# Kernel tuning notes

Hardware: AMD Instinct MI355X
Metric: run time of the kernel (lower is better)

Reference implementation:

```python
"""One inference step of a 4-layer hybrid decoder trunk, run for a prompt group and a
sample group that share every parameter array.

Layer pattern: even layers run HGRN2 (gated linear recurrence with state expansion) and
multi-head latent attention (MLA) as parallel head groups behind one combined input
projection and one output projection; odd layers run GLA (gated linear attention with a
low-rank gate). Every layer is followed by a squared-ReLU MLP. Pre-RMSNorm before every
sub-layer, plain residual adds, one final RMSNorm.

Inputs:
  x_prompt   (BATCH, SEQ, D_MODEL)          positions 0..SEQ-1
  x_sample   (DEC_BATCH, DEC_SEQ, D_MODEL)  positions PAST_LEN..PAST_LEN+DEC_SEQ-1
  cache_mla  (N_EVEN, N_PHYS_PAGES, PAGE_SIZE, LAT_DIM)  paged MLA rows [normed c_kv | roped k_pe]
  state_hgrn (N_EVEN, DEC_BATCH, HG_HEADS, HG_KDIM, HG_VDIM)
  state_gla  (N_ODD, DEC_BATCH, GLA_HEADS, GLA_HK, GLA_HV)
  page_table (DEC_BATCH, PAST_LEN // PAGE_SIZE) int32, logical page -> physical page
  followed by the weights.
Returns the tuple
  (y_prompt          (BATCH, SEQ, D_MODEL),
   y_sample          (DEC_BATCH, DEC_SEQ, D_MODEL),
   mla_rows_prompt   (N_EVEN, BATCH, SEQ, LAT_DIM),
   mla_rows_sample   (N_EVEN, DEC_BATCH, DEC_SEQ, LAT_DIM),
   hgrn_state_prompt (N_EVEN, BATCH, HG_HEADS, HG_KDIM, HG_VDIM),
   hgrn_state_sample (N_EVEN, DEC_BATCH, HG_HEADS, HG_KDIM, HG_VDIM),
   gla_state_prompt  (N_ODD, BATCH, GLA_HEADS, GLA_HK, GLA_HV),
   gla_state_sample  (N_ODD, DEC_BATCH, GLA_HEADS, GLA_HK, GLA_HV))
"""
import jax, jax.numpy as jnp
from jax import lax
import numpy as np

D_MODEL = 1024
BATCH = 8
SEQ = 2048
DEPTH = 4
DEC_BATCH = 32
DEC_SEQ = 8
PAST_LEN = 16384
PAGE_SIZE = 128

N_EVEN = (DEPTH + 1) // 2
N_ODD = DEPTH // 2
HG_HEADS = 4
HG_KDIM = 128
HG_VDIM = D_MODEL // 2 // HG_HEADS
HG_QDIM = HG_HEADS * HG_KDIM
HG_WIDTH = HG_HEADS * HG_VDIM
MLA_HEADS = 4
QK_NOPE = 128
QK_ROPE = 64
V_HEAD = 128
Q_LORA = 384
KV_LORA = 256
LAT_DIM = KV_LORA + QK_ROPE
MLA_WIDTH = MLA_HEADS * V_HEAD
MLA_SCALE = (QK_NOPE + QK_ROPE) ** -0.5
ROPE_THETA = 10000.0
Q_BLOCK = 128
NEG_BIG = -1e30
TINY = 1e-30
GLA_HEADS = 4
GLA_KEY = D_MODEL // 2
GLA_VAL = D_MODEL
GLA_HK = GLA_KEY // GLA_HEADS
GLA_HV = GLA_VAL // GLA_HEADS
GATE_RANK = 16
GATE_TAU = 16.0
D_FF = 4 * D_MODEL
CHUNK = 64
EPS = 1e-6

EVEN_SPLIT = [HG_QDIM, HG_QDIM, HG_WIDTH, HG_WIDTH, Q_LORA, KV_LORA, QK_ROPE]
EVEN_COLS = sum(EVEN_SPLIT)
ODD_SPLIT = [GLA_KEY, GLA_KEY, GLA_VAL, GLA_VAL, GATE_RANK]
ODD_COLS = sum(ODD_SPLIT)


def _split(x, sizes):
    idx = np.cumsum(sizes)[:-1].tolist()
    return jnp.split(x, idx, axis=-1)


def rmsnorm(x, w):
    xf = x.astype(jnp.float32)
    y = xf * lax.rsqrt(jnp.mean(xf * xf, axis=-1, keepdims=True) + EPS)
    return (y * w.astype(jnp.float32)).astype(x.dtype)


def rope(x, pos):
    half = x.shape[-1] // 2
    inv = ROPE_THETA ** (-jnp.arange(half, dtype=jnp.float32) / half)
    ang = pos.astype(jnp.float32)[:, None] * inv[None, :]
    cos = jnp.cos(ang)[:, None, :]
    sin = jnp.sin(ang)[:, None, :]
    x1 = x[..., :half].astype(jnp.float32)
    x2 = x[..., half:].astype(jnp.float32)
    return jnp.concatenate([x1 * cos - x2 * sin, x1 * sin + x2 * cos], axis=-1).astype(x.dtype)


def gated_linear_scan(q, k, v, log_f, s0):
    '''Per-token recurrence S_t = diag(exp(log_f_t)) S_{t-1} + k_t^T v_t, o_t = q_t S_t,
    evaluated chunkwise (exact per-token causality inside each chunk).
    q, k, log_f: (B, T, H, K); v: (B, T, H, V); s0: (B, H, K, V).'''
    B, T, H, K = q.shape
    V = v.shape[-1]
    L = min(CHUNK, T)
    n = -(-T // L)
    pad = n * L - T

    def blocks(a):
        a = jnp.pad(a.astype(jnp.float32), ((0, 0), (0, pad), (0, 0), (0, 0)))
        return a.reshape(B, n, L, H, a.shape[-1]).transpose(1, 0, 3, 2, 4)

    qc, kc, vc, gc = blocks(q), blocks(k), blocks(v), blocks(log_f)
    causal = jnp.tril(jnp.ones((L, L), dtype=bool))[:, :, None]

    def step(S, inp):
        qb, kb, vb, gb = inp
        b = jnp.cumsum(gb, axis=2)
        o_inter = jnp.einsum('bhtk,bhkv->bhtv', qb * jnp.exp(b), S)
        diff = b[:, :, :, None, :] - b[:, :, None, :, :]
        decay = jnp.where(causal, jnp.exp(jnp.minimum(diff, 0.0)), 0.0)
        scores = jnp.sum(qb[:, :, :, None, :] * decay * kb[:, :, None, :, :], axis=-1)
        o = o_inter + jnp.einsum('bhts,bhsv->bhtv', scores, vb)
        b_last = b[:, :, -1, :]
        k_dec = kb * jnp.exp(b_last[:, :, None, :] - b)
        S_new = jnp.exp(b_last)[..., None] * S + jnp.einsum('bhsk,bhsv->bhkv', k_dec, vb)
        return S_new, o

    S, o = lax.scan(step, s0.astype(jnp.float32), (qc, kc, vc, gc))
    o = o.transpose(1, 0, 3, 2, 4).reshape(B, n * L, H, V)[:, :T]
    return o.astype(v.dtype), S.astype(s0.dtype)


def hgrn2_mixer(q_raw, f_raw, i_raw, g_raw, lb, norm_w, s0):
    B, T, _ = q_raw.shape
    shp_k = (B, T, HG_HEADS, HG_KDIM)
    z = f_raw.reshape(shp_k).astype(jnp.float32)
    lbh = lb.reshape(HG_HEADS, HG_KDIM).astype(jnp.float32)
    f = lbh + (1.0 - lbh) * jax.nn.sigmoid(z)
    log_f = jnp.log(jnp.maximum(f, TINY))
    k = (1.0 - lbh) * jax.nn.sigmoid(-z)
    q = jax.nn.silu(q_raw.reshape(shp_k)) * (HG_KDIM ** -0.5)
    v = i_raw.reshape(B, T, HG_HEADS, HG_VDIM)
    o, s_new = gated_linear_scan(q, k, v, log_f, s0)
    o = rmsnorm(o, norm_w) * jax.nn.silu(g_raw.reshape(B, T, HG_HEADS, HG_VDIM))
    return o.reshape(B, T, HG_WIDTH), s_new


def mla_attend(q_lat, q_pe, lat, q_pos, k_pos):
    c_kv = lat[..., :KV_LORA]
    k_pe = lat[..., KV_LORA:]
    s = (jnp.einsum('bqhc,bkc->bhqk', q_lat, c_kv, preferred_element_type=jnp.float32)
         + jnp.einsum('bqhr,bkr->bhqk', q_pe, k_pe, preferred_element_type=jnp.float32)) * MLA_SCALE
    s = jnp.where(k_pos[None, :] <= q_pos[:, None], s, NEG_BIG)
    p = jax.nn.softmax(s, axis=-1)
    return jnp.einsum('bhqk,bkc->bqhc', p.astype(lat.dtype), c_kv)


def mla_mixer(c_q, c_kv_raw, k_r, pos, past_lat, q_norm_w, w_uq, kv_norm_w, w_uk, w_uv):
    B, T, _ = c_q.shape
    q = (rmsnorm(c_q, q_norm_w) @ w_uq).reshape(B, T, MLA_HEADS, QK_NOPE + QK_ROPE)
    q_nope = q[..., :QK_NOPE]
    q_pe = rope(q[..., QK_NOPE:], pos)
    c_kv = rmsnorm(c_kv_raw, kv_norm_w)
    k_pe = rope(k_r[:, :, None, :], pos)[:, :, 0, :]
    rows = jnp.concatenate([c_kv, k_pe], axis=-1)
    q_lat = jnp.einsum('bthn,hcn->bthc', q_nope, w_uk)
    if past_lat is None:
        blk = min(Q_BLOCK, T)
        nb = T // blk

        def blockwise(a):
            return a.reshape(B, nb, blk, *a.shape[2:]).swapaxes(0, 1)

        out = lax.map(lambda qs: mla_attend(qs[0], qs[1], rows, qs[2], pos),
                      (blockwise(q_lat), blockwise(q_pe), pos.reshape(nb, blk)))
        out = out.swapaxes(0, 1).reshape(B, T, MLA_HEADS, KV_LORA)
    else:
        lat = jnp.concatenate([past_lat, rows], axis=1)
        k_pos = jnp.arange(lat.shape[1])
        out = mla_attend(q_lat, q_pe, lat, pos, k_pos)
    o = jnp.einsum('bthc,hcv->bthv', out, w_uv)
    return o.reshape(B, T, MLA_WIDTH), rows


def even_mixer(h, pos, past_lat, s0, lb, w_in, hg_norm_w, q_norm_w, w_uq, kv_norm_w, w_uk, w_uv, w_out):
    hq, hf, hi, hg, cq, ckv, kr = _split(h @ w_in, EVEN_SPLIT)
    o_a, s_new = hgrn2_mixer(hq, hf, hi, hg, lb, hg_norm_w, s0)
    o_b, rows = mla_mixer(cq, ckv, kr, pos, past_lat, q_norm_w, w_uq, kv_norm_w, w_uk, w_uv)
    return jnp.concatenate([o_a, o_b], axis=-1) @ w_out, rows, s_new


def gla_mixer(h, s0, w_in, w_a2, b_a, norm_w, w_out):
    B, T, _ = h.shape
    q, k, v, r, a1 = _split(h @ w_in, ODD_SPLIT)
    log_a = jax.nn.log_sigmoid((a1 @ w_a2 + b_a).astype(jnp.float32)) / GATE_TAU
    shp_k = (B, T, GLA_HEADS, GLA_HK)
    o, s_new = gated_linear_scan(q.reshape(shp_k) * (GLA_HK ** -0.5), k.reshape(shp_k),
                                 v.reshape(B, T, GLA_HEADS, GLA_HV), log_a.reshape(shp_k), s0)
    o = rmsnorm(o, norm_w) * jax.nn.silu(r.reshape(B, T, GLA_HEADS, GLA_HV))
    return o.reshape(B, T, GLA_VAL) @ w_out, s_new


def sq_relu_mlp(h, w_up, w_down):
    a = jax.nn.relu(h @ w_up)
    return (a * a) @ w_down


def setup_inputs(seed: int = 0) -> dict:
    key = jax.random.key(seed)
    ks = jax.random.split(key, 25)
    f32 = jnp.float32

    def nrm(k, shape, scale):
        return jax.random.normal(k, shape, f32) * scale

    def gain(k, shape):
        return 1.0 + 0.02 * jax.random.normal(k, shape, f32)

    n_pages = PAST_LEN // PAGE_SIZE
    n_used = DEC_BATCH * n_pages
    n_phys = -(-n_used * 5 // 4)
    page_table = jax.random.permutation(ks[5], n_phys)[:n_used].reshape(DEC_BATCH, n_pages).astype(jnp.int32)
    return {
        'x_prompt': nrm(ks[0], (BATCH, SEQ, D_MODEL), 1.0),
        'x_sample': nrm(ks[1], (DEC_BATCH, DEC_SEQ, D_MODEL), 1.0),
        'cache_mla': nrm(ks[2], (N_EVEN, n_phys, PAGE_SIZE, LAT_DIM), 1.0),
        'state_hgrn': nrm(ks[3], (N_EVEN, DEC_BATCH, HG_HEADS, HG_KDIM, HG_VDIM), 0.5),
        'state_gla': nrm(ks[4], (N_ODD, DEC_BATCH, GLA_HEADS, GLA_HK, GLA_HV), 0.5),
        'page_table': page_table,
        'norm_mix': gain(ks[6], (DEPTH, D_MODEL)),
        'norm_mlp': gain(ks[7], (DEPTH, D_MODEL)),
        'norm_final': gain(ks[8], (D_MODEL,)),
        'w_in_even': nrm(ks[9], (N_EVEN, D_MODEL, EVEN_COLS), D_MODEL ** -0.5),
        'lower_bounds': nrm(ks[10], (N_EVEN, HG_QDIM), 0.5),
        'hgrn_norm': gain(ks[11], (N_EVEN, HG_VDIM)),
        'q_norm': gain(ks[12], (N_EVEN, Q_LORA)),
        'w_uq': nrm(ks[13], (N_EVEN, Q_LORA, MLA_HEADS * (QK_NOPE + QK_ROPE)), Q_LORA ** -0.5),
        'kv_norm': gain(ks[14], (N_EVEN, KV_LORA)),
        'w_uk': nrm(ks[15], (N_EVEN, MLA_HEADS, KV_LORA, QK_NOPE), QK_NOPE ** -0.5),
        'w_uv': nrm(ks[16], (N_EVEN, MLA_HEADS, KV_LORA, V_HEAD), KV_LORA ** -0.5),
        'w_out_even': nrm(ks[17], (N_EVEN, HG_WIDTH + MLA_WIDTH, D_MODEL), (HG_WIDTH + MLA_WIDTH) ** -0.5),
        'w_in_odd': nrm(ks[18], (N_ODD, D_MODEL, ODD_COLS), D_MODEL ** -0.5),
        'w_alpha2': nrm(ks[19], (N_ODD, GATE_RANK, GLA_KEY), GATE_RANK ** -0.5),
        'b_alpha': nrm(ks[20], (N_ODD, GLA_KEY), 0.01),
        'gla_norm': gain(ks[21], (N_ODD, GLA_HV)),
        'w_out_odd': nrm(ks[22], (N_ODD, GLA_VAL, D_MODEL), GLA_VAL ** -0.5),
        'w_up': nrm(ks[23], (DEPTH, D_MODEL, D_FF), D_MODEL ** -0.5),
        'w_down': nrm(ks[24], (DEPTH, D_FF, D_MODEL), D_FF ** -0.5),
    }


def reference(x_prompt, x_sample, cache_mla, state_hgrn, state_gla, page_table, norm_mix, norm_mlp,
              norm_final, w_in_even, lower_bounds, hgrn_norm, q_norm, w_uq, kv_norm, w_uk, w_uv,
              w_out_even, w_in_odd, w_alpha2, b_alpha, gla_norm, w_out_odd, w_up, w_down):
    B, T, _ = x_prompt.shape
    Bd, Td, _ = x_sample.shape
    n_pages = page_table.shape[1]
    past_len = n_pages * PAGE_SIZE
    pos_p = jnp.arange(T)
    pos_s = past_len + jnp.arange(Td)
    p_lb = jax.nn.softmax(lower_bounds.astype(jnp.float32), axis=0)
    lbs = jnp.cumsum(p_lb, axis=0) - p_lb[0]
    zero_hg = jnp.zeros((B, HG_HEADS, HG_KDIM, HG_VDIM), x_prompt.dtype)
    zero_gla = jnp.zeros((B, GLA_HEADS, GLA_HK, GLA_HV), x_prompt.dtype)

    xp, xs = x_prompt, x_sample
    mla_p, mla_s, hg_p, hg_s, gla_p, gla_s = [], [], [], [], [], []
    for layer in range(DEPTH):
        hp = rmsnorm(xp, norm_mix[layer])
        hs = rmsnorm(xs, norm_mix[layer])
        if layer % 2 == 0:
            e = layer // 2
            past = cache_mla[e][page_table].reshape(Bd, past_len, LAT_DIM)
            wts = (lbs[e], w_in_even[e], hgrn_norm[e], q_norm[e], w_uq[e], kv_norm[e],
                   w_uk[e], w_uv[e], w_out_even[e])
            dp, rows_p, sp = even_mixer(hp, pos_p, None, zero_hg, *wts)
            ds, rows_s, ss = even_mixer(hs, pos_s, past, state_hgrn[e], *wts)
            mla_p.append(rows_p)
            mla_s.append(rows_s)
            hg_p.append(sp)
            hg_s.append(ss)
        else:
            o = layer // 2
            wts = (w_in_odd[o], w_alpha2[o], b_alpha[o], gla_norm[o], w_out_odd[o])
            dp, sp = gla_mixer(hp, zero_gla, *wts)
            ds, ss = gla_mixer(hs, state_gla[o], *wts)
            gla_p.append(sp)
            gla_s.append(ss)
        xp = xp + dp
        xs = xs + ds
        xp = xp + sq_relu_mlp(rmsnorm(xp, norm_mlp[layer]), w_up[layer], w_down[layer])
        xs = xs + sq_relu_mlp(rmsnorm(xs, norm_mlp[layer]), w_up[layer], w_down[layer])

    y_prompt = rmsnorm(xp, norm_final)
    y_sample = rmsnorm(xs, norm_final)
    return (y_prompt, y_sample, jnp.stack(mla_p), jnp.stack(mla_s), jnp.stack(hg_p),
            jnp.stack(hg_s), jnp.stack(gla_p), jnp.stack(gla_s))
```

## Files before the change

### kernel.hip

```cpp
#include <hip/hip_runtime.h>
#include <cstdio>
#include <cstdint>
#define MK_ONE_LAUNCH 1
#ifndef MK_REPEAT
#define MK_REPEAT 0
#endif
#define MK_PROBE_PART 7
namespace mk {
#define LAS __attribute__((address_space(3)))
typedef unsigned short bf16_t;
typedef short bf16x8 __attribute__((ext_vector_type(8)));
typedef short s16x4 __attribute__((ext_vector_type(4)));
typedef float f32x4 __attribute__((ext_vector_type(4)));
typedef unsigned u32x4 __attribute__((ext_vector_type(4)));
typedef unsigned u32x2 __attribute__((ext_vector_type(2)));

constexpr int D = 1024, NP = 16384, NS = 256, NTOK = NP + NS, SEQ = 2048, DSEQ = 8, PAST = 16384, PAGE = 128, NPAGES = 128, NPHYS = 5120;
constexpr int FF = 4096, LAT = 320, QL_LD = 1280, NE1 = 2816, NQ2 = 1280, KOE = 1536, NO1 = 3584;
constexpr int NSPLIT = 16, NSE = 2 * NSPLIT;
constexpr float EPS = 1e-6f;
constexpr float QSCALE = 0.07216878364870322f * 1.4426950408889634f;

constexpr size_t MiB = 1u << 20;
constexpr size_t WS_CTL = 0, CTL_BYTES = 2 * MiB;
constexpr size_t WS_WINE = 2 * MiB;
constexpr size_t WS_WQ2 = WS_WINE + 2ull * NE1 * 1024 * 2;
constexpr size_t WS_WOUTE = WS_WQ2 + 2ull * NQ2 * 384 * 2;
constexpr size_t WS_WINO = WS_WOUTE + 2ull * 1024 * KOE * 2;
constexpr size_t WS_WOUTO = WS_WINO + 2ull * NO1 * 1024 * 2;
constexpr size_t WS_WUP = WS_WOUTO + 2ull * 1024 * 1024 * 2;
constexpr size_t WS_WDOWN = WS_WUP + 4ull * FF * 1024 * 2;
constexpr size_t WS_LBS = WS_WDOWN + 4ull * FF * 1024 * 2;
constexpr size_t WS_ROPE = WS_LBS + 4096;
constexpr size_t WS_X = (WS_ROPE + 2056ull * 64 * 4 + 4095) & ~(size_t)4095;
constexpr size_t WS_XB = WS_X + (size_t)NTOK * D * 4;
constexpr size_t WS_SSQ = WS_XB + (size_t)NTOK * D * 2;
constexpr size_t WS_QH = WS_SSQ + (size_t)NTOK * 16 * 4;
constexpr size_t WS_KK = WS_QH + (size_t)NTOK * 512 * 2;
constexpr size_t WS_LOGF = WS_KK + (size_t)NTOK * 512 * 2;
constexpr size_t WS_V = WS_LOGF + (size_t)NTOK * 512 * 4;
constexpr size_t WS_G = WS_V + (size_t)NTOK * 1024 * 2;
constexpr size_t WS_CKV = WS_G + (size_t)NTOK * 1024 * 2;
constexpr size_t WS_KR = WS_CKV + (size_t)NTOK * 256 * 4;
constexpr size_t WS_CQ = WS_KR + (size_t)NTOK * 64 * 4;
constexpr size_t WS_SSQCQ = WS_CQ + (size_t)NTOK * 384 * 2;
constexpr size_t WS_KVL = WS_SSQCQ + (size_t)NTOK * 16 * 4;
constexpr size_t WS_QL = WS_KVL + (size_t)NTOK * LAT * 2;
constexpr size_t WS_OA = WS_QL + (size_t)NTOK * QL_LD * 2;
constexpr size_t WS_FFB = WS_OA + (size_t)NTOK * KOE * 2;
constexpr size_t WS_PO = WS_FFB + (size_t)NTOK * FF * 2;
constexpr size_t WS_PML = WS_PO + 32ull * NSE * 32 * 256 * 4;
constexpr size_t WS_SEGH = WS_PML + 32ull * NSE * 32 * 2 * 4;
constexpr size_t WS_SEGD = WS_SEGH + 32ull * 8 * 128 * 256 * 4;
constexpr size_t WS_END = WS_SEGD + 32ull * 8 * 128 * 4;
constexpr int CW_BAR = 4096;
constexpr int CW_QUEUE = 16384;

constexpr int RING_BYTES = 131072, PRO_BYTES = 8 * 17408  , SCL_OFF = PRO_BYTES  , MISC_OFF = SCL_OFF + 2048, LDS_BYTES = MISC_OFF + 2048;

__device__ __forceinline__ unsigned cvt_pk_bf16(float lo, float hi) { unsigned r; asm volatile("v_cvt_pk_bf16_f32 %0, %1, %2" : "=v"(r) : "v"(lo), "v"(hi)); return r; }
__device__ __forceinline__ float bf2f(bf16_t b) { return __uint_as_float(((unsigned)b) << 16); }
__device__ __forceinline__ float bflo(unsigned w) { return __uint_as_float(w << 16); }
__device__ __forceinline__ float bfhi(unsigned w) { return __uint_as_float(w & 0xffff0000u); }
__device__ __forceinline__ float fexp2(float x) { return __builtin_amdgcn_exp2f(x); }
__device__ __forceinline__ float fexp(float x) { return __builtin_amdgcn_exp2f(x * 1.4426950408889634f); }
__device__ __forceinline__ float frcp(float x) { return __builtin_amdgcn_rcpf(x); }
__device__ __forceinline__ float sigm(float x) { return frcp(1.f + fexp(-x)); }
__device__ __forceinline__ float wave_sum(float v) {
#pragma unroll
    for (int o = 1; o < 64; o <<= 1) v += __shfl_xor(v, o);
    return v;
}
__device__ __forceinline__ int rope_idx(int row) { return row < NP ? (row & (SEQ - 1)) : SEQ + ((row - NP) & (DSEQ - 1)); }

#define XB_TMO      128
#define XB_XCNT(j)  (256  + 64 * (j))
#define XB_XSUB(j)  (1280 + 64 * (j))
#define XB_XGEN(j)  (2304 + 64 * (j))
#define XB_TOP      3328
#define XB_TOPGEN   3392
#define XCD_BAR_WORDS 3456
#define XB_SPIN_CAP (1u << 18)
__device__ __forceinline__ unsigned xb_ld(unsigned* p)              { return __hip_atomic_load(p, __ATOMIC_RELAXED, __HIP_MEMORY_SCOPE_AGENT); }
__device__ __forceinline__ unsigned xb_add(unsigned* p, unsigned v) { return __hip_atomic_fetch_add(p, v, __ATOMIC_RELAXED, __HIP_MEMORY_SCOPE_AGENT); }
__device__ __forceinline__ unsigned xb_xcc_id() { return (unsigned)__builtin_amdgcn_s_getreg((3 << 11) | 20) & 0xFu; }
#define XB_SPIN(cond, bar) do { unsigned _sp = 0; while (cond) { __builtin_amdgcn_s_sleep(1); \
    if ((++_sp & 255u) == 0u) { if (xb_ld(&(bar)[XB_TMO])) break; if (_sp > XB_SPIN_CAP) { atomicAdd(&(bar)[XB_TMO], 1u); break; } } } } while (0)
struct XcdBarrier { unsigned* bar; unsigned x; volatile LAS unsigned* st; };
__device__ __forceinline__ XcdBarrier xcd_barrier_post(unsigned* bar, volatile LAS unsigned* st) {
    XcdBarrier b; b.bar = bar; b.x = xb_xcc_id(); b.st = st;
    if (threadIdx.x == 0) (void)xb_add(&bar[XB_XCNT(b.x)], 1u);
    return b;
}
__device__ __forceinline__ void xcd_barrier_complete(unsigned* bar, unsigned x, unsigned& nloc, unsigned& nx) {
    const unsigned G = gridDim.x * gridDim.y * gridDim.z;
    unsigned sum, cnt, mine, sp = 0u;
    for (;;) {
        sum = 0u; cnt = 0u; mine = 0u;
#pragma unroll
        for (unsigned j = 0; j < 16; ++j) { const unsigned c = xb_ld(&bar[XB_XCNT(j)]); sum += c; cnt += (c > 0u) ? 1u : 0u; mine = (j == x) ? c : mine; }
        if (sum == G) break;
        __builtin_amdgcn_s_sleep(1);
        if ((++sp & 255u) == 0u) { if (xb_ld(&bar[XB_TMO])) break; if (sp > XB_SPIN_CAP) { atomicAdd(&bar[XB_TMO], 1u); break; } }
    }
    nloc = mine > 0u ? mine : 1u; nx = cnt > 0u ? cnt : 1u;
}
__device__ __forceinline__ void xcd_barrier(const XcdBarrier& b) {
    asm volatile("s_waitcnt vmcnt(0)" ::: "memory");
    __syncthreads();
    if (threadIdx.x == 0) {
        unsigned* bar = b.bar;
        __builtin_amdgcn_s_waitcnt(0);
        unsigned nloc = b.st[0], nx = b.st[1];
        if (nloc == 0u) { xcd_barrier_complete(bar, b.x, nloc, nx); b.st[0] = nloc; b.st[1] = nx; }
        const unsigned old = xb_add(&bar[XB_XSUB(b.x)], 1u);
        const unsigned gen = old / nloc;
        if (old + 1u == (gen + 1u) * nloc) {
            __builtin_amdgcn_fence(__ATOMIC_RELEASE, "agent");
            asm volatile("s_waitcnt vmcnt(0)" ::: "memory");
            const unsigned og = xb_add(&bar[XB_TOP], 1u);
            const unsigned tg = og / nx;
            if (og + 1u == (tg + 1u) * nx) xb_add(&bar[XB_TOPGEN], 1u);
            else XB_SPIN(xb_ld(&bar[XB_TOPGEN]) == tg, bar);
            __builtin_amdgcn_fence(__ATOMIC_ACQUIRE, "agent");
            xb_add(&bar[XB_XGEN(b.x)], 1u);
            asm volatile("s_waitcnt vmcnt(0)" ::: "memory");
        } else {
            XB_SPIN(xb_ld(&bar[XB_XGEN(b.x)]) == gen, bar);
            __builtin_amdgcn_fence(__ATOMIC_ACQUIRE, "agent");
            asm volatile("s_waitcnt vmcnt(0)" ::: "memory");
        }
    }
    __syncthreads();
}

constexpr int BM = 256, BK = 64, HALF = 128, HTB = HALF * BK * 2, NXCD = 8, WGM = 8;
__host__ __device__ __forceinline__ int lds_byte(int r, int c) { const int st = (r >> 4) * 2 + (c >> 5), rr = r & 15, cc = c & 31, ob = rr * 64 + cc * 2; return st * 1024 + (ob ^ (((ob >> 9) & 1) << 5)); }
__host__ __device__ __forceinline__ void stage_rc(int b, int& R, int& C) { const int st = b / 1024, sb = b % 1024, swz = sb ^ (((sb >> 9) & 1) << 5); R = (st >> 1) * 16 + swz / 64; C = (st & 1) * 32 + (swz % 64) / 2; }
__host__ __device__ __forceinline__ int perm32(int rho) { const int n = rho >> 4, i = rho & 15; return 8 * (i >> 2) + 4 * n + (i & 3); }
struct Unit { int pm, pn, idx; };
struct Gemm { const bf16_t* A; const bf16_t* Bt; int lda, ldb, M, N, K; };
struct RowScale { const float* part; int stride, np4; float inv_n; };
struct StaticOrder {
    int nM, nN, nwg, G, c;
    __device__ void init(int M, int N, int G_, int c_) { nM = M / BM; nN = N / BM; nwg = nM * nN; G = G_; c = c_; }
    __device__ bool next(int i, Unit& u) const {
        const long L = (long)i * G + c; if (L >= nwg) return false;
        int wgid = (int)L; { const int q = nwg / NXCD, r = nwg % NXCD, xcd = wgid % NXCD, off = wgid / NXCD; wgid = (xcd < r ? xcd * (q + 1) : r * (q + 1) + (xcd - r) * q) + off; }
        const int nig = WGM * nN, gid = wgid / nig, fm = gid * WGM, gsz = (nM - fm) < WGM ? (nM - fm) : WGM;
        u.pm = fm + ((wgid % nig) % gsz); u.pn = (wgid % nig) / gsz; u.idx = i; return true;
    }
};
template <bool SCALE>
__device__ __forceinline__ void rs_fill(LAS unsigned char* ldsbase, const RowScale& rs, const Unit& u, int tid) {
    if constexpr (SCALE) {
        if (tid < 256) {
            const f32x4* p = (const f32x4*)(rs.part + (size_t)(u.pm * BM + tid) * rs.stride); float s = 0.f;
            for (int j = 0; j < rs.np4; ++j) { const f32x4 v = p[j]; s += (v[0] + v[1]) + (v[2] + v[3]); }
            ((LAS float*)(ldsbase + SCL_OFF))[(u.idx & 1) * 256 + tid] = rsqrtf(s * rs.inv_n + EPS);
        }
    }
}
template <class Epi, bool SCALE>
__device__ __forceinline__ void gemm_phase(LAS unsigned char* lds, const Gemm g, const StaticOrder& S, const Epi& E, const RowScale rs) {
    int tid = threadIdx.x; asm volatile("" : "+v"(tid));
    const int wid = __builtin_amdgcn_readfirstlane(tid >> 6), lane = tid & 63, wr = wid >> 2, wc = wid & 3, fr = lane & 15, fq = lane >> 4;
    const int K = g.K, nt = K / BK;
    unsigned voffA[2], voffB[2];
#pragma unroll
    for (int i = 0; i < 2; ++i) { int R, C; stage_rc(tid * 16 + i * 8192, R, C); const int Rb = (R & ~31) + perm32(R & 31);
        voffA[i] = (unsigned)(R * g.lda + C) * 2u; voffB[i] = (unsigned)(Rb * g.ldb + C) * 2u; }
    const size_t kstep = (size_t)(BK * 2);
    const size_t hstepA = (size_t)HALF * g.lda * 2, hstepB = (size_t)HALF * g.ldb * 2;
    const size_t tstepA = 2 * hstepA, tstepB = 2 * hstepB;
    const unsigned ldsw = (unsigned)wid * 1024u;
    const int aoff = lds_byte(wr * 64 + fr, fq * 8), boff = lds_byte(wc * 32 + fr, fq * 8);
#define PG8_SA(b, h) (((b) * 2 + (h)) * HTB)
#define PG8_SB(b, h) ((4 + (b) * 2 + (h)) * HTB)
#define PG8_STAGE(bufoff, gbase, voff) do { _Pragma("unroll") for (int _i = 0; _i < 2; ++_i) \
        __builtin_amdgcn_global_load_lds((const unsigned*)((const char*)(gbase) + (voff)[_i]), (LAS unsigned*)(lds + (bufoff) + ldsw + _i * 8192), 16, 0, 0); } while (0)
#define PG8_LDA(dst, b, h) do { _Pragma("unroll") for (int m = 0; m < 4; ++m) _Pragma("unroll") for (int k = 0; k < 2; ++k) dst[m][k] = *(const LAS bf16x8*)(lds + PG8_SA(b, h) + aoff + m * 2048 + k * 1024); } while (0)
#define PG8_LDB(dst, b, h) do { _Pragma("unroll") for (int n = 0; n < 2; ++n) _Pragma("unroll") for (int k = 0; k < 2; ++k) dst[n][k] = *(const LAS bf16x8*)(lds + PG8_SB(b, h) + boff + n * 2048 + k * 1024); } while (0)
#define PG8_MMA(ai, bj, At, Bt) do { __builtin_amdgcn_s_setprio(1); _Pragma("unroll") for (int m = 0; m < 4; ++m) _Pragma("unroll") for (int n = 0; n < 2; ++n) _Pragma("unroll") for (int k = 0; k < 2; ++k) \
        acc[ai][bj][m][n] = __builtin_amdgcn_mfma_f32_16x16x32_bf16(Bt[n][k], At[m][k], acc[ai][bj][m][n], 0, 0, 0); __builtin_amdgcn_s_setprio(0); } while (0)
#define PG8_WAIT_V(n) asm volatile("s_waitcnt vmcnt(" #n ")" ::: "memory")
#define PG8_WAIT_L(n) asm volatile("s_waitcnt lgkmcnt(" #n ")" ::: "memory")
#define PG8_BAR __builtin_amdgcn_s_barrier()
#define PG8_SCHED __builtin_amdgcn_sched_barrier(0)
    Unit cur, nxt; int ui = 0;
    if (!S.next(0, cur)) return;
    f32x4 acc[2][2][4][2];
#pragma unroll
    for (int a = 0; a < 2; ++a)
#pragma unroll
        for (int b = 0; b < 2; ++b)
#pragma unroll
            for (int m = 0; m < 4; ++m)
#pragma unroll
                for (int n = 0; n < 2; ++n) acc[a][b][m][n] = (f32x4){0.f, 0.f, 0.f, 0.f};
    bf16x8 At[4][2], B0[2][2], B1[2][2];
    const char* cA = (const char*)g.A + (size_t)cur.pm * tstepA; const char* cB = (const char*)g.Bt + (size_t)cur.pn * tstepB;
    rs_fill<SCALE>(lds, rs, cur, tid);
    PG8_STAGE(PG8_SB(0, 0), cB, voffB); PG8_STAGE(PG8_SB(0, 1), cB + hstepB, voffB); PG8_STAGE(PG8_SA(0, 0), cA, voffA); PG8_STAGE(PG8_SA(0, 1), cA + hstepA, voffA);
    if (wr == 1) PG8_BAR;
    PG8_WAIT_V(2); PG8_BAR;
    PG8_STAGE(PG8_SB(1, 0), cB + kstep, voffB); PG8_STAGE(PG8_SA(1, 0), cA + kstep, voffA); PG8_STAGE(PG8_SB(1, 1), cB + hstepB + kstep, voffB);
    PG8_WAIT_V(6); PG8_BAR;
    for (;;) {
        const bool has_next = S.next(ui + 1, nxt);
        const char* nA = has_next ? (const char*)g.A + (size_t)nxt.pm * tstepA : cA; const char* nB = has_next ? (const char*)g.Bt + (size_t)nxt.pn * tstepB : cB;
#pragma unroll 1
        for (int t = 0; t < nt; t += 2) {
            const bool last = (t == nt - 2);
            const char* a1 = cA + (size_t)(t + 1) * kstep;
            const char* a2 = last ? nA : cA + (size_t)(t + 2) * kstep; const char* b2 = last ? nB : cB + (size_t)(t + 2) * kstep;
            const char* a3 = a2 + kstep; const char* b3 = b2 + kstep;
            if (last && has_next) rs_fill<SCALE>(lds, rs, nxt, tid);
            PG8_LDB(B0, 0, 0); PG8_LDB(B1, 0, 1); PG8_SCHED; PG8_LDA(At, 0, 0); PG8_STAGE(PG8_SA(1, 1), a1 + hstepA, voffA);
            PG8_WAIT_V(8); PG8_WAIT_L(0); PG8_BAR; PG8_MMA(0, 0, At, B0); PG8_MMA(0, 1, At, B1); PG8_BAR; PG8_SCHED;
            PG8_LDA(At, 0, 1); PG8_STAGE(PG8_SB(0, 0), b2, voffB); PG8_STAGE(PG8_SB(0, 1), b2 + hstepB, voffB); PG8_STAGE(PG8_SA(0, 0), a2, voffA);
            PG8_WAIT_V(8); PG8_WAIT_L(0); PG8_BAR; PG8_MMA(1, 0, At, B0); PG8_MMA(1, 1, At, B1); PG8_BAR; PG8_SCHED;
            PG8_LDB(B0, 1, 0); PG8_LDB(B1, 1, 1); PG8_SCHED; PG8_LDA(At, 1, 0); PG8_STAGE(PG8_SA(0, 1), a2 + hstepA, voffA);
            PG8_WAIT_V(8); PG8_WAIT_L(0); PG8_BAR; PG8_MMA(0, 0, At, B0); PG8_MMA(0, 1, At, B1); PG8_BAR; PG8_SCHED;
            PG8_LDA(At, 1, 1); PG8_STAGE(PG8_SB(1, 0), b3, voffB); PG8_STAGE(PG8_SB(1, 1), b3 + hstepB, voffB); PG8_STAGE(PG8_SA(1, 0), a3, voffA);
            PG8_WAIT_V(8); PG8_WAIT_L(0); PG8_BAR; PG8_MMA(1, 0, At, B0); PG8_MMA(1, 1, At, B1); PG8_BAR; PG8_SCHED;
        }
        if (wr == 0) PG8_BAR;
        { int fr_ = fr, fq_ = fq; asm volatile("" : "+v"(fr_), "+v"(fq_));
          E(acc, cur, wr, wc, fr_, fq_, (const LAS float*)(lds + SCL_OFF) + (cur.idx & 1) * 256); }
        if (!has_next) break;
#pragma unroll
        for (int a = 0; a < 2; ++a)
#pragma unroll
            for (int b = 0; b < 2; ++b)
#pragma unroll
                for (int m = 0; m < 4; ++m)
#pragma unroll
                    for (int n = 0; n < 2; ++n) acc[a][b][m][n] = (f32x4){0.f, 0.f, 0.f, 0.f};
        cur = nxt; cA = nA; cB = nB; ++ui;
        if (wr == 1) PG8_BAR;
    }
    PG8_WAIT_V(0);
    PG8_BAR;
#undef PG8_SA
#undef PG8_SB
#undef PG8_STAGE
#undef PG8_LDA
#undef PG8_LDB
#undef PG8_MMA
#undef PG8_WAIT_V
#undef PG8_WAIT_L
#undef PG8_BAR
#undef PG8_SCHED
}

#define EPI_ROWS_BEGIN  _Pragma("unroll") for (int ai = 0; ai < 2; ++ai) _Pragma("unroll") for (int m = 0; m < 4; ++m) { \
        const int rl = ai * HALF + wr * 64 + m * 16 + fr; const int row = u.pm * BM + rl; (void)row;
#define EPI_ROWS_END asm volatile("" ::: "memory"); }
__device__ __forceinline__ void st_bf8(bf16_t* p, const f32x4 a, const f32x4 b) { u32x4 w; w.x = cvt_pk_bf16(a[0], a[1]); w.y = cvt_pk_bf16(a[2], a[3]); w.z = cvt_pk_bf16(b[0], b[1]); w.w = cvt_pk_bf16(b[2], b[3]); *(u32x4*)p = w; }
__device__ __forceinline__ float sq8(const f32x4 a, const f32x4 b) { return (a[0] * a[0] + a[1] * a[1]) + (a[2] * a[2] + a[3] * a[3]) + (b[0] * b[0] + b[1] * b[1]) + (b[2] * b[2] + b[3] * b[3]); }
__device__ __forceinline__ float silu1(float x) { return x * frcp(1.f + fexp(-x)); }

struct EpiInEven {
    bf16_t* Qh; bf16_t* KK; float* LOGF; bf16_t* V; bf16_t* G; float* CKV; float* KR; bf16_t* CQ; float* SSQCQ; const float* lbs;
    __device__ __forceinline__ void operator()(const f32x4 (&acc)[2][2][4][2], const Unit& u, int wr, int wc, int fr, int fq, const LAS float* scl) const {
        const int pn = u.pn;
        EPI_ROWS_BEGIN
            const float s = scl[rl];
#pragma unroll
            for (int bj = 0; bj < 2; ++bj) {
                const int cl = bj * HALF + wc * 32 + 8 * fq;
                f32x4 a = acc[ai][bj][m][0] * s, b = acc[ai][bj][m][1] * s;
                if (pn < 2) {
#pragma unroll
                    for (int j = 0; j < 4; ++j) { a[j] = silu1(a[j]) * 0.08838834764831845f; b[j] = silu1(b[j]) * 0.08838834764831845f; }
                    st_bf8(Qh + (size_t)row * 512 + pn * 256 + cl, a, b);
                } else if (pn < 4) {
                    const int c = (pn - 2) * 256 + cl; const f32x4 l0 = *(const f32x4*)(lbs + c), l1 = *(const f32x4*)(lbs + c + 4);
                    f32x4 lf0, lf1, k0, k1;
#pragma unroll
                    for (int j = 0; j < 4; ++j) {
                        { const float z = a[j], lb = l0[j], sp = sigm(z), sn = sigm(-z); lf0[j] = __logf(fmaxf(lb + (1.f - lb) * sp, 1e-30f)); k0[j] = (1.f - lb) * sn; }
                        { const float z = b[j], lb = l1[j], sp = sigm(z), sn = sigm(-z); lf1[j] = __logf(fmaxf(lb + (1.f - lb) * sp, 1e-30f)); k1[j] = (1.f - lb) * sn; }
                    }
                    *(f32x4*)(LOGF + (size_t)row * 512 + c) = lf0; *(f32x4*)(LOGF + (size_t)row * 512 + c + 4) = lf1;
                    st_bf8(KK + (size_t)row * 512 + c, k0, k1);
                } else if (pn < 6) {
                    st_bf8(V + (size_t)row * 512 + (pn - 4) * 256 + cl, a, b);
                } else if (pn < 8) {
#pragma unroll
                    for (int j = 0; j < 4; ++j) { a[j] = silu1(a[j]); b[j] = silu1(b[j]); }
                    st_bf8(G + (size_t)row * 512 + (pn - 6) * 256 + cl, a, b);
                } else if (pn == 8) {
                    *(f32x4*)(CKV + (size_t)row * 256 + cl) = a; *(f32x4*)(CKV + (size_t)row * 256 + cl + 4) = b;
                } else if (pn == 9 || bj == 0) {
                    const int c = (pn - 9) * 256 + cl;
                    st_bf8(CQ + (size_t)row * 384 + c, a, b);
                    float ss = sq8(a, b); ss += __shfl_xor(ss, 16); ss += __shfl_xor(ss, 32);
                    if (fq == 0) SSQCQ[(size_t)row * 16 + (pn == 9 ? bj * 4 + wc : 8 + wc)] = ss;
                } else if (wc < 2) {
                    const int c = wc * 32 + 8 * fq;
                    *(f32x4*)(KR + (size_t)row * 64 + c) = a; *(f32x4*)(KR + (size_t)row * 64 + c + 4) = b;
                }
            }
        EPI_ROWS_END
    }
};
struct EpiQ2 {
    bf16_t* QL; const float* rope;
    __device__ __forceinline__ void operator()(const f32x4 (&acc)[2][2][4][2], const Unit& u, int wr, int wc, int fr, int fq, const LAS float* scl) const {
        const int pn = u.pn;
        if (pn < 4) {
            EPI_ROWS_BEGIN
                const float s = scl[rl]; bf16_t* dst = QL + (size_t)row * QL_LD + pn * LAT + wc * 32 + 8 * fq;
                st_bf8(dst, acc[ai][0][m][0] * s, acc[ai][0][m][1] * s); st_bf8(dst + HALF, acc[ai][1][m][0] * s, acc[ai][1][m][1] * s);
            EPI_ROWS_END
        } else {
            const int g = (wc & 1) * 4 + fq;
            EPI_ROWS_BEGIN
                const float s = scl[rl]; const float* rp = rope + rope_idx(row) * 64 + 4 * g;
                const f32x4 c = *(const f32x4*)rp, sn = *(const f32x4*)(rp + 32);
#pragma unroll
                for (int bj = 0; bj < 2; ++bj) {
                    const f32x4 a = acc[ai][bj][m][0] * s, b = acc[ai][bj][m][1] * s, o1 = a * c - b * sn, o2 = a * sn + b * c;
                    bf16_t* dst = QL + (size_t)row * QL_LD + (bj * 2 + (wc >> 1)) * LAT + 256 + 4 * g;
                    u32x2 w1, w2; w1.x = cvt_pk_bf16(o1[0], o1[1]); w1.y = cvt_pk_bf16(o1[2], o1[3]); w2.x = cvt_pk_bf16(o2[0], o2[1]); w2.y = cvt_pk_bf16(o2[2], o2[3]);
                    *(u32x2*)dst = w1; *(u32x2*)(dst + 32) = w2;
                }
            EPI_ROWS_END
        }
    }
};
struct EpiOutRes {
    const float* resP; const float* resS; float* X; bf16_t* XB; float* SSQ;
    __device__ __forceinline__ void operator()(const f32x4 (&acc)[2][2][4][2], const Unit& u, int wr, int wc, int fr, int fq, const LAS float* scl) const {
        EPI_ROWS_BEGIN
            const float* rr = row < NP ? resP + (size_t)row * D : resS + (size_t)(row - NP) * D;
            float ss = 0.f;
#pragma unroll
            for (int bj = 0; bj < 2; ++bj) {
                const int c = u.pn * BM + bj * HALF + wc * 32 + 8 * fq;
                const f32x4 a = acc[ai][bj][m][0] + *(const f32x4*)(rr + c), b = acc[ai][bj][m][1] + *(const f32x4*)(rr + c + 4);
                *(f32x4*)(X + (size_t)row * D + c) = a; *(f32x4*)(X + (size_t)row * D + c + 4) = b;
                st_bf8(XB + (size_t)row * D + c, a, b);
                ss += sq8(a, b);
            }
            ss += __shfl_xor(ss, 16); ss += __shfl_xor(ss, 32);
            if (fq == 0) SSQ[(size_t)row * 16 + u.pn * 4 + wc] = ss;
        EPI_ROWS_END
    }
};
struct EpiUp {
    bf16_t* FFB;
    __device__ __forceinline__ void operator()(const f32x4 (&acc)[2][2][4][2], const Unit& u, int wr, int wc, int fr, int fq, const LAS float* scl) const {
        EPI_ROWS_BEGIN
            const float s = scl[rl];
#pragma unroll
            for (int bj = 0; bj < 2; ++bj) {
                f32x4 a = acc[ai][bj][m][0] * s, b = acc[ai][bj][m][1] * s;
#pragma unroll
                for (int j = 0; j < 4; ++j) { const float x = fmaxf(a[j], 0.f), y = fmaxf(b[j], 0.f); a[j] = x * x; b[j] = y * y; }
                st_bf8(FFB + (size_t)row * FF + u.pn * BM + bj * HALF + wc * 32 + 8 * fq, a, b);
            }
        EPI_ROWS_END
    }
};
struct EpiInOdd {
    bf16_t* Qh; bf16_t* KK; bf16_t* V; bf16_t* G; float* LOGF; const float* ba;
    __device__ __forceinline__ void operator()(const f32x4 (&acc)[2][2][4][2], const Unit& u, int wr, int wc, int fr, int fq, const LAS float* scl) const {
        const int pn = u.pn;
        EPI_ROWS_BEGIN
            const float s = scl[rl];
#pragma unroll
            for (int bj = 0; bj < 2; ++bj) {
                const int cl = bj * HALF + wc * 32 + 8 * fq;
                f32x4 a = acc[ai][bj][m][0] * s, b = acc[ai][bj][m][1] * s;
                if (pn < 2) { a = a * 0.08838834764831845f; b = b * 0.08838834764831845f; st_bf8(Qh + (size_t)row * 512 + pn * 256 + cl, a, b); }
                else if (pn < 4) st_bf8(KK + (size_t)row * 512 + (pn - 2) * 256 + cl, a, b);
                else if (pn < 8) st_bf8(V + (size_t)row * 1024 + (pn - 4) * 256 + cl, a, b);
                else if (pn < 12) {
#pragma unroll
                    for (int j = 0; j < 4; ++j) { a[j] = silu1(a[j]); b[j] = silu1(b[j]); }
                    st_bf8(G + (size_t)row * 1024 + (pn - 8) * 256 + cl, a, b);
                } else {
                    const int c = (pn - 12) * 256 + cl; const f32x4 b0 = *(const f32x4*)(ba + c), b1 = *(const f32x4*)(ba + c + 4);
                    f32x4 l0, l1;
#pragma unroll
                    for (int j = 0; j < 4; ++j) {
                        { const float x = a[j] + b0[j]; l0[j] = (fminf(x, 0.f) - __logf(1.f + fexp(-fabsf(x)))) * 0.0625f; }
                        { const float x = b[j] + b1[j]; l1[j] = (fminf(x, 0.f) - __logf(1.f + fexp(-fabsf(x)))) * 0.0625f; }
                    }
                    *(f32x4*)(LOGF + (size_t)row * 512 + c) = l0; *(f32x4*)(LOGF + (size_t)row * 512 + c + 4) = l1;
                }
            }
        EPI_ROWS_END
    }
};
struct Args { const void* in[25]; float* out; unsigned char* ws; int ph_lo, ph_hi, qrep, pad; };
typedef const __attribute__((address_space(4))) Args* KArgs;
struct Frame {
    LAS unsigned char* lds; volatile LAS unsigned* MISC; unsigned* ctl; unsigned char* ws;
    int tid, lane, wave, G, gw, NGW;
};
#define IN_F(i) ((const float*)args->in[i])
constexpr size_t OUT_YP = 0, OUT_YS = OUT_YP + (size_t)NP * D, OUT_MRP = OUT_YS + (size_t)NS * D, OUT_MRS = OUT_MRP + (size_t)2 * NP * LAT, OUT_HSP = OUT_MRS + (size_t)2 * NS * LAT,
                 OUT_HSS = OUT_HSP + (size_t)2 * 8 * 4 * 128 * 128, OUT_GSP = OUT_HSS + (size_t)2 * 32 * 4 * 128 * 128, OUT_GSS = OUT_GSP + (size_t)2 * 8 * 4 * 128 * 256;
#define WSP(T, off) ((T*)(F.ws + (off)))

struct TJob { const float* W; const float* gain; bf16_t* WT; int ldw, scol, K, ncols, ldt, drow, dk0; };
__device__ __forceinline__ void transpose_item(const TJob& J, int item, LAS float* scr, int lane) {
    const int nblk = J.ncols / 64, kb = item / nblk, nb = item % nblk, k0 = 64 * kb, n0 = 64 * nb;
    const int r = lane >> 4, c4 = (lane & 15) * 4;
    const float* src = J.W + (size_t)(k0 + r) * J.ldw + J.scol + n0 + c4;
    f32x4 v[16];
#pragma unroll
    for (int i = 0; i < 16; ++i) v[i] = *(const f32x4*)(src + (size_t)(4 * i) * J.ldw);
    const int c = lane & 7;
    f32x4 g0 = (f32x4){1.f, 1.f, 1.f, 1.f}, g1 = g0;
    if (J.gain) { g0 = *(const f32x4*)(J.gain + k0 + 8 * c); g1 = *(const f32x4*)(J.gain + k0 + 8 * c + 4); }
#pragma unroll
    for (int i = 0; i < 16; ++i) *(LAS f32x4*)(scr + (4 * i + r) * 68 + c4) = v[i];
    asm volatile("s_waitcnt lgkmcnt(0)" ::: "memory");
#pragma unroll
    for (int j = 0; j < 8; ++j) { const int n = (lane >> 3) + 8 * j; const LAS float* s = scr + (8 * c) * 68 + n;
        u32x4 o; o.x = cvt_pk_bf16(s[0 * 68] * g0[0], s[1 * 68] * g0[1]); o.y = cvt_pk_bf16(s[2 * 68] * g0[2], s[3 * 68] * g0[3]); o.z = cvt_pk_bf16(s[4 * 68] * g1[0], s[5 * 68] * g1[1]); o.w = cvt_pk_bf16(s[6 * 68] * g1[2], s[7 * 68] * g1[3]);
        *(u32x4*)(J.WT + (size_t)(J.drow + n0 + n) * J.ldt + J.dk0 + k0 + 8 * c) = o; }
    asm volatile("s_waitcnt lgkmcnt(0)" ::: "memory");
}
__device__ __forceinline__ TJob get_job(const Frame& F, KArgs args, int j) {
    TJob J;
    if (j < 10) { const int e = j / 5, s = j % 5; const float* W = IN_F(9) + (size_t)e * 1024 * 2752; bf16_t* WT = WSP(bf16_t, WS_WINE) + (size_t)e * NE1 * 1024;
        const float* gn = IN_F(6) + (2 * e) * 1024;
        if (s == 0) J = TJob{W, gn, WT, 2752, 0, 1024, 2048, 1024, 0, 0};
        else if (s == 1) J = TJob{W, gn, WT, 2752, 2432, 1024, 256, 1024, 2048, 0};
        else if (s == 2) J = TJob{W, gn, WT, 2752, 2048, 1024, 384, 1024, 2304, 0};
        else if (s == 3) J = TJob{W, gn, WT, 2752, 2688, 1024, 64, 1024, 2688, 0};
        else J = TJob{IN_F(17) + (size_t)e * 1024 * 1024, nullptr, WSP(bf16_t, WS_WOUTE) + (size_t)e * 1024 * KOE, 1024, 0, 512, 1024, KOE, 0, 0};
    } else if (j < 14) { const int o = (j - 10) >> 1;
        if (((j - 10) & 1) == 0) J = TJob{IN_F(18) + (size_t)o * 1024 * 3088, IN_F(6) + (2 * o + 1) * 1024, WSP(bf16_t, WS_WINO) + (size_t)o * NO1 * 1024, 3088, 0, 1024, 3072, 1024, 0, 0};
        else J = TJob{IN_F(22) + (size_t)o * 1024 * 1024, nullptr, WSP(bf16_t, WS_WOUTO) + (size_t)o * 1024 * 1024, 1024, 0, 1024, 1024, 1024, 0, 0};
    } else { const int l = (j - 14) >> 1;
        if (((j - 14) & 1) == 0) J = TJob{IN_F(23) + (size_t)l * 1024 * FF, IN_F(7) + l * 1024, WSP(bf16_t, WS_WUP) + (size_t)l * FF * 1024, FF, 0, 1024, FF, 1024, 0, 0};
        else J = TJob{IN_F(24) + (size_t)l * FF * 1024, nullptr, WSP(bf16_t, WS_WDOWN) + (size_t)l * 1024 * FF, 1024, 0, FF, 1024, FF, 0, 0};
    }
    return J;
}
__device__ __forceinline__ void p0_prologue(Frame& F, KArgs args) {
#ifndef MK_PROBE_PART
#define MK_PROBE_PART 7
#endif
    const int part = args->qrep ? MK_PROBE_PART : 7;
    LAS float* scr = (LAS float*)(F.lds + F.wave * 17408);
    if (part & 1) for (int j = 0; j < 22; ++j) { const TJob J = get_job(F, args, j); const int nit = (J.K / 64) * (J.ncols / 64);
        for (int it = F.gw; it < nit; it += F.NGW) transpose_item(J, it, scr, F.lane); }
    __syncthreads();
    LAS float* sm = (LAS float*)(F.lds);
    if (part & 2) for (int it = blockIdx.x; it < 512; it += F.G) {
        const int kind = it >> 8, r = it & 255, e = r >> 7, h = (r >> 5) & 3, c8 = r & 31;
        __syncthreads();
        if (kind == 0) {
            for (int i = F.tid; i < 1024; i += 512) sm[i] = IN_F(15)[((size_t)((e * 4 + h) * 256 + c8 * 8 + (i >> 7))) * 128 + (i & 127)];
            __syncthreads();
            if (F.tid < 384) { const int k = F.tid; const f32x4* a = (const f32x4*)(IN_F(13) + (size_t)(e * 384 + k) * 768 + h * 192); float acc[8] = {};
#pragma unroll 8
                for (int n4 = 0; n4 < 32; ++n4) { const f32x4 av = a[n4];
#pragma unroll
                    for (int c = 0; c < 8; ++c) { const f32x4 bv = *(const LAS f32x4*)(sm + c * 128 + n4 * 4); acc[c] += (av[0] * bv[0] + av[1] * bv[1]) + (av[2] * bv[2] + av[3] * bv[3]); } }
                const float gq = IN_F(12)[e * 384 + k] * QSCALE; bf16_t* dst = WSP(bf16_t, WS_WQ2) + ((size_t)e * NQ2 + h * 256 + c8 * 8) * 384 + k;
#pragma unroll
                for (int c = 0; c < 8; ++c) dst[(size_t)c * 384] = (bf16_t)(cvt_pk_bf16(acc[c] * gq, 0.f) & 0xffffu); }
        } else {
            for (int i = F.tid; i < 1024; i += 512) sm[i] = IN_F(16)[((size_t)((e * 4 + h) * 256 + c8 * 8 + (i >> 7))) * 128 + (i & 127)];
            __syncthreads();
            for (int n = F.tid; n < 1024; n += 512) { const float* wo = IN_F(17) + ((size_t)e * 1024 + 512 + h * 128) * 1024 + n; float acc[8] = {};
#pragma unroll 16
                for (int v = 0; v < 128; ++v) { const float x = wo[(size_t)v * 1024];
#pragma unroll
                    for (int c = 0; c < 8; ++c) acc[c] += sm[c * 128 + v] * x; }
                u32x4 o; o.x = cvt_pk_bf16(acc[0], acc[1]); o.y = cvt_pk_bf16(acc[2], acc[3]); o.z = cvt_pk_bf16(acc[4], acc[5]); o.w = cvt_pk_bf16(acc[6], acc[7]);
                *(u32x4*)(WSP(bf16_t, WS_WOUTE) + ((size_t)e * 1024 + n) * KOE + 512 + h * 256 + c8 * 8) = o; }
        }
    }
    if (!(part & 4)) return;
    const int gt = blockIdx.x * 512 + F.tid, NT = F.G * 512;
    for (int idx = gt; idx < 2 * 256 * 384; idx += NT) {
        const int k = idx % 384, cc = (idx / 384) & 255, e = idx / (384 * 256), hh = cc >> 6, w6 = cc & 63, g = w6 >> 3, i = w6 & 7, sj = i < 4 ? 4 * g + i : 32 + 4 * g + (i - 4);
        const float v = IN_F(13)[(size_t)(e * 384 + k) * 768 + hh * 192 + 128 + sj] * IN_F(12)[e * 384 + k] * QSCALE;
        WSP(bf16_t, WS_WQ2)[((size_t)e * NQ2 + 1024 + cc) * 384 + k] = (bf16_t)(cvt_pk_bf16(v, 0.f) & 0xffffu); }
    for (int idx = gt; idx < 2 * 8 * 1024; idx += NT) {
        const int k = idx & 1023, jp = (idx >> 10) & 7, o = idx >> 13; const f32x4* ar = (const f32x4*)(IN_F(18) + (size_t)(o * 1024 + k) * 3088 + 3072);
        const f32x4 a0 = ar[0], a1 = ar[1], a2 = ar[2], a3 = ar[3]; const float gn = IN_F(6)[(2 * o + 1) * 1024 + k];
        const float av[16] = {a0[0], a0[1], a0[2], a0[3], a1[0], a1[1], a1[2], a1[3], a2[0], a2[1], a2[2], a2[3], a3[0], a3[1], a3[2], a3[3]};
#pragma unroll 4
        for (int j = jp * 64; j < jp * 64 + 64; ++j) { float s = 0.f;
#pragma unroll
            for (int r = 0; r < 16; ++r) s += av[r] * IN_F(19)[(size_t)(o * 16 + r) * 512 + j];
            WSP(bf16_t, WS_WINO)[((size_t)o * NO1 + 3072 + j) * 1024 + k] = (bf16_t)(cvt_pk_bf16(s * gn, 0.f) & 0xffffu); } }
    for (int idx = gt; idx < 2 * 64 * 128; idx += NT) {
        const int e = idx >> 13, r = idx & 8191; *(u32x4*)(WSP(bf16_t, WS_WINE) + ((size_t)e * NE1 + 2752) * 1024 + (size_t)r * 8) = (u32x4){0u, 0u, 0u, 0u}; }
    for (int idx = gt; idx < 512; idx += NT) {
        const float a = IN_F(10)[idx], b = IN_F(10)[512 + idx], mx = fmaxf(a, b), ea = __expf(a - mx), eb = __expf(b - mx);
        WSP(float, WS_LBS)[idx] = 0.f; WSP(float, WS_LBS)[512 + idx] = eb / (ea + eb); }
    for (int idx = gt; idx < 2056 * 32; idx += NT) {
        const int j = idx & 31, pi = idx >> 5; const double pos = (double)(pi < SEQ ? pi : PAST + (pi - SEQ));
        const double inv = exp2(-(double)j * (13.287712379549449 / 32.0)), ang = pos * inv, n = rint(ang * 0.15915494309189535), r = ang - n * 6.283185307179586;
        WSP(float, WS_ROPE)[(size_t)pi * 64 + j] = cosf((float)r); WSP(float, WS_ROPE)[(size_t)pi * 64 + 32 + j] = sinf((float)r); }
    for (int m = F.gw; m < NTOK; m += F.NGW) {
        const float* xr = m < NP ? IN_F(0) + (size_t)m * D : IN_F(1) + (size_t)(m - NP) * D; float s = 0.f;
#pragma unroll
        for (int j = 0; j < 4; ++j) { const f32x4 v = *(const f32x4*)(xr + j * 256 + F.lane * 4); s += (v[0] * v[0] + v[1] * v[1]) + (v[2] * v[2] + v[3] * v[3]);
            u32x2 w; w.x = cvt_pk_bf16(v[0], v[1]); w.y = cvt_pk_bf16(v[2], v[3]); *(u32x2*)(WSP(bf16_t, WS_XB) + (size_t)m * D + j * 256 + F.lane * 4) = w; }
        s = wave_sum(s);
        if (F.lane < 16) WSP(float, WS_SSQ)[(size_t)m * 16 + F.lane] = F.lane == 0 ? s : 0.f;
    }
}

__device__ __forceinline__ void finalize_rows(Frame& F, KArgs args, int e) {
    const float* CKV = WSP(float, WS_CKV); const float* KR = WSP(float, WS_KR); bf16_t* KVL = WSP(bf16_t, WS_KVL); const float* rope = WSP(float, WS_ROPE);
    int lane_ = F.lane; asm volatile("" : "+v"(lane_));
    const f32x4 w4 = *(const f32x4*)(IN_F(14) + e * 256 + lane_ * 4);
    for (int r = F.gw; r < NTOK; r += F.NGW) {
        const f32x4 v = *(const f32x4*)(CKV + (size_t)r * 256 + lane_ * 4);
        const float ss = wave_sum((v[0] * v[0] + v[1] * v[1]) + (v[2] * v[2] + v[3] * v[3])), rs = rsqrtf(ss * (1.f / 256.f) + EPS);
        const f32x4 o = v * rs * w4;
        float* od = r < NP ? (args->out + OUT_MRP) + ((size_t)e * NP + r) * LAT : (args->out + OUT_MRS) + ((size_t)e * NS + (r - NP)) * LAT;
        *(f32x4*)(od + lane_ * 4) = o;
        u32x2 w; w.x = cvt_pk_bf16(o[0], o[1]); w.y = cvt_pk_bf16(o[2], o[3]); *(u32x2*)(KVL + (size_t)r * LAT + lane_ * 4) = w;
        if (lane_ < 32) { const float x1 = KR[(size_t)r * 64 + lane_], x2 = KR[(size_t)r * 64 + 32 + lane_]; const float* rp = rope + (size_t)rope_idx(r) * 64;
            const float c = rp[lane_], sn = rp[32 + lane_], a = x1 * c - x2 * sn, b = x1 * sn + x2 * c;
            od[256 + lane_] = a; od[288 + lane_] = b;
            KVL[(size_t)r * LAT + 256 + lane_] = (bf16_t)(cvt_pk_bf16(a, 0.f) & 0xffffu); KVL[(size_t)r * LAT + 288 + lane_] = (bf16_t)(cvt_pk_bf16(b, 0.f) & 0xffffu); }
    }
}

constexpr int KP = 656, KT_BYTES = 64 * KP;
#define NEG_INF (-__builtin_inff())
__device__ __forceinline__ s16x4 tr_read(const LAS unsigned char* p) { return __builtin_amdgcn_ds_read_tr16_b64_v4i16((LAS s16x4*)p); }
__device__ __forceinline__ bf16x8 pack_frag(const f32x4 a, const f32x4 b) { u32x4 w; w.x = cvt_pk_bf16(a[0], a[1]); w.y = cvt_pk_bf16(a[2], a[3]); w.z = cvt_pk_bf16(b[0], b[1]); w.w = cvt_pk_bf16(b[2], b[3]); return __builtin_bit_cast(bf16x8, w); }
__device__ __forceinline__ bf16x8 join_frag(const s16x4 a, const s16x4 b) { return (bf16x8){a[0], a[1], a[2], a[3], b[0], b[1], b[2], b[3]}; }
template <int NKB, int NCB, bool MASK>
__device__ __forceinline__ void attn_tile(const LAS unsigned char* kt, int key0, int cbase, const bf16x8 (&qf)[10], f32x4 (&O)[NCB], float& m, float& l, int lane, int keyabs0, int limit) {
    const int fr = lane & 15, g = lane >> 4;
    f32x4 S[NKB];
#pragma unroll
    for (int kb = 0; kb < NKB; ++kb) { S[kb] = (f32x4){0.f, 0.f, 0.f, 0.f};
        const LAS unsigned char* kr = kt + (key0 + kb * 16 + fr) * KP + g * 16;
#pragma unroll
        for (int ds = 0; ds < 10; ++ds) S[kb] = __builtin_amdgcn_mfma_f32_16x16x32_bf16(*(const LAS bf16x8*)(kr + ds * 64), qf[ds], S[kb], 0, 0, 0);
        asm volatile("" ::: "memory"); }
    if constexpr (MASK) {
#pragma unroll
        for (int kb = 0; kb < NKB; ++kb)
#pragma unroll
            for (int i = 0; i < 4; ++i) if (keyabs0 + key0 + kb * 16 + 4 * g + i > limit) S[kb][i] = NEG_INF;
    }
    float mx = NEG_INF;
#pragma unroll
    for (int kb = 0; kb < NKB; ++kb) mx = fmaxf(fmaxf(mx, fmaxf(S[kb][0], S[kb][1])), fmaxf(S[kb][2], S[kb][3]));
    mx = fmaxf(mx, __shfl_xor(mx, 16)); mx = fmaxf(mx, __shfl_xor(mx, 32));
    const float mn = fmaxf(m, mx), mu = (mn == NEG_INF) ? 0.f : mn, alpha = fexp2(m - mu);
    float ls = 0.f;
#pragma unroll
    for (int kb = 0; kb < NKB; ++kb)
#pragma unroll
        for (int i = 0; i < 4; ++i) { const float p = fexp2(S[kb][i] - mu); S[kb][i] = p; ls += p; }
    l = l * alpha + ls; m = mn;
#pragma unroll
    for (int cb = 0; cb < NCB; ++cb) O[cb] = O[cb] * alpha;
#pragma unroll
    for (int p2 = 0; p2 < NKB / 2; ++p2) {
        const bf16x8 pf = pack_frag(S[2 * p2], S[2 * p2 + 1]);
        const LAS unsigned char* vr = kt + (key0 + 32 * p2 + 4 * g + (fr >> 2)) * KP + (cbase + 4 * (fr & 3)) * 2;
#pragma unroll
        for (int cb = 0; cb < NCB; ++cb) { const bf16x8 a = join_frag(tr_read(vr + cb * 32), tr_read(vr + cb * 32 + 16 * KP)); O[cb] = __builtin_amdgcn_mfma_f32_16x16x32_bf16(a, pf, O[cb], 0, 0, 0);
            if ((cb & 3) == 3) asm volatile("" ::: "memory"); }
    }
}
__device__ __forceinline__ void attn_prompt_unit(Frame& F, int b, int qb) {
    const bf16_t* KVL = WSP(bf16_t, WS_KVL); const bf16_t* QL = WSP(bf16_t, WS_QL); bf16_t* OA = WSP(bf16_t, WS_OA);
    int tid_ = F.tid; asm volatile("" : "+v"(tid_));
    const int w = F.wave, lane = tid_ & 63, fr = lane & 15, g = lane >> 4, h = w & 3, half = w >> 2;
    const int pos = 32 * qb + 16 * half + fr, row = b * SEQ + pos;
    bf16x8 qf[10];
#pragma unroll
    for (int ds = 0; ds < 10; ++ds) qf[ds] = *(const bf16x8*)(QL + (size_t)row * QL_LD + h * LAT + ds * 32 + g * 8);
    f32x4 O[16];
#pragma unroll
    for (int cb = 0; cb < 16; ++cb) O[cb] = (f32x4){0.f, 0.f, 0.f, 0.f};
    float m = NEG_INF, l = 0.f;
    const int ntiles = (qb >> 1) + 1;
    const u32x4* src = (const u32x4*)(KVL + (size_t)b * SEQ * LAT);
    u32x4 st[5];
#define PA_LOAD(kt) do { _Pragma("unroll") for (int i = 0; i < 5; ++i) st[i] = src[(size_t)(kt) * 2560 + tid_ + 512 * i]; } while (0)
#define PA_WRITE(buf) do { _Pragma("unroll") for (int i = 0; i < 5; ++i) { const int ch = tid_ + 512 * i, key = ch / 40, c16 = ch % 40; *(LAS u32x4*)(F.lds + (buf) * KT_BYTES + key * KP + c16 * 16) = st[i]; } } while (0)
    PA_LOAD(0); PA_WRITE(0); __syncthreads();
    for (int kt = 0; kt < ntiles; ++kt) {
        if (kt + 1 < ntiles) PA_LOAD(kt + 1);
        const LAS unsigned char* kb = F.lds + (kt & 1) * KT_BYTES;
        attn_tile<4, 16, true>(kb, 0, 0, qf, O, m, l, lane, 64 * kt, pos);
        if (kt + 1 < ntiles) PA_WRITE((kt + 1) & 1);
        __syncthreads();
    }
#undef PA_LOAD
#undef PA_WRITE
    l += __shfl_xor(l, 16); l += __shfl_xor(l, 32);
    const float inv = 1.f / l;
    bf16_t* dst = OA + (size_t)row * KOE + 512 + h * 256 + 4 * g;
#pragma unroll
    for (int cb = 0; cb < 16; ++cb) { const f32x4 o = O[cb] * inv; u32x2 wv; wv.x = cvt_pk_bf16(o[0], o[1]); wv.y = cvt_pk_bf16(o[2], o[3]); *(u32x2*)(dst + cb * 16) = wv; }
}
__device__ __forceinline__ void attn_decode_unit(Frame& F, KArgs args, int e, int bd, int sp) {
    const bf16_t* KVL = WSP(bf16_t, WS_KVL); const bf16_t* QL = WSP(bf16_t, WS_QL); float* PO = WSP(float, WS_PO); float* PML = WSP(float, WS_PML);
    const float* cache = IN_F(2) + (size_t)e * NPHYS * PAGE * LAT;
    int tid_ = F.tid; asm volatile("" : "+v"(tid_));
    const int w = F.wave, lane = tid_ & 63, fr = lane & 15, g = lane >> 4, rg = w & 1, kh = (w >> 1) & 1, ch = w >> 2;
    const int rr = 16 * rg + fr, td = rr >> 2, h = rr & 3, row = NP + bd * DSEQ + td;
    bf16x8 qf[10];
#pragma unroll
    for (int ds = 0; ds < 10; ++ds) qf[ds] = *(const bf16x8*)(QL + (size_t)row * QL_LD + h * LAT + ds * 32 + g * 8);
    f32x4 O[8];
#pragma unroll
    for (int cb = 0; cb < 8; ++cb) O[cb] = (f32x4){0.f, 0.f, 0.f, 0.f};
    float m = NEG_INF, l = 0.f;
    constexpr int PPS = NPAGES / NSPLIT, NT = 2 * PPS;
    f32x4 st[10];
#define DA_LOAD(t) do { const int pg = ((const int*)args->in[5])[bd * NPAGES + sp * PPS + ((t) >> 1)]; const f32x4* bp = (const f32x4*)(cache + ((size_t)pg * PAGE + ((t) & 1) * 64) * LAT); \
        _Pragma("unroll") for (int i = 0; i < 10; ++i) st[i] = __builtin_nontemporal_load(bp + tid_ + 512 * i); } while (0)
#define DA_WRITE(buf) do { _Pragma("unroll") for (int i = 0; i < 10; ++i) { const int idx = tid_ + 512 * i, key = idx / 80, d4 = idx % 80; u32x2 wv; wv.x = cvt_pk_bf16(st[i][0], st[i][1]); wv.y = cvt_pk_bf16(st[i][2], st[i][3]); \
        *(LAS u32x2*)(F.lds + (buf) * KT_BYTES + key * KP + d4 * 8) = wv; } } while (0)
    DA_LOAD(0); DA_WRITE(0); __syncthreads();
    for (int t = 0; t < NT; ++t) {
        if (t + 1 < NT) DA_LOAD(t + 1);
        attn_tile<2, 8, false>(F.lds + (t & 1) * KT_BYTES, 32 * kh, 128 * ch, qf, O, m, l, lane, 0, 0);
        if (t + 1 < NT) DA_WRITE((t + 1) & 1);
        __syncthreads();
    }
#undef DA_LOAD
#undef DA_WRITE
    if (sp == NSPLIT - 1) {
        for (int i = tid_; i < 320 + 24 * 41; i += 512) {
            if (i < 320) { const int key = i / 40, c16 = i % 40; *(LAS u32x4*)(F.lds + key * KP + c16 * 16) = *(const u32x4*)(KVL + (size_t)(NP + bd * DSEQ + key) * LAT + c16 * 8); }
            else { const int j = i - 320; *(LAS u32x4*)(F.lds + 8 * KP + j * 16) = (u32x4){0u, 0u, 0u, 0u}; }
        }
        __syncthreads();
        if (kh == 0) attn_tile<2, 8, true>(F.lds, 0, 128 * ch, qf, O, m, l, lane, PAST, PAST + td);
        __syncthreads();
    }
    l += __shfl_xor(l, 16); l += __shfl_xor(l, 32);
    const int se = sp * 2 + kh; const size_t pr = ((size_t)(bd * NSE + se) * 32 + rr);
#pragma unroll
    for (int cb = 0; cb < 8; ++cb) *(f32x4*)(PO + pr * 256 + 128 * ch + 16 * cb + 4 * g) = O[cb];
    if (ch == 0 && g == 0) { PML[pr * 2] = m; PML[pr * 2 + 1] = l; }
}
__device__ __forceinline__ void attn_decode_combine(Frame& F) {
    const float* PO = WSP(float, WS_PO); const float* PML = WSP(float, WS_PML); bf16_t* OA = WSP(bf16_t, WS_OA);
    for (int r = F.gw; r < 32 * 32; r += F.NGW) {
        const int bd = r >> 5, rr = r & 31, td = rr >> 2, h = rr & 3;
        float mm = NEG_INF, ll = 0.f;
        if (F.lane < NSE) { const size_t pr = ((size_t)(bd * NSE + F.lane) * 32 + rr); mm = PML[pr * 2]; ll = PML[pr * 2 + 1]; }
        float M = mm;
#pragma unroll
        for (int o = 1; o < 64; o <<= 1) M = fmaxf(M, __shfl_xor(M, o));
        const float wgt = (F.lane < NSE) ? fexp2(mm - M) : 0.f; const float L = wave_sum(wgt * ll);
        f32x4 acc = (f32x4){0.f, 0.f, 0.f, 0.f};
        for (int se = 0; se < NSE; ++se) { const float ws_ = __shfl(wgt, se); acc = acc + *(const f32x4*)(PO + ((size_t)(bd * NSE + se) * 32 + rr) * 256 + F.lane * 4) * ws_; }
        const float inv = 1.f / L; u32x2 wv; wv.x = cvt_pk_bf16(acc[0] * inv, acc[1] * inv); wv.y = cvt_pk_bf16(acc[2] * inv, acc[3] * inv);
        *(u32x2*)(OA + (size_t)(NP + bd * DSEQ + td) * KOE + 512 + h * 256 + F.lane * 4) = wv;
    }
}

template <int NV, int INIT, bool FULL>
__device__ __forceinline__ void scan_unit(Frame& F, const float* nw, const float* s0, float* sout, float* segH, float* segD, int nprev, int ldo, int row0, int T, int h) {
    constexpr int VD = 128 * NV, LDV = 4 * VD, PV = 2 * VD + 16, PQ = 272, PK = 144;
    constexpr int O_QT0 = 0, O_QH = 64 * PQ, O_KH = 2 * 64 * PQ, O_KLT = 3 * 64 * PQ, O_VT = O_KLT + 128 * PK, O_DEC = O_VT + 64 * PV, O_XS = O_DEC + 512, O_NRM = O_XS + 8192;
    constexpr size_t SEGSZ = (size_t)128 * VD;
    static_assert(O_NRM + 2048 <= RING_BYTES, "scan LDS");
    const bf16_t* Qh = WSP(bf16_t, WS_QH); const bf16_t* KK = WSP(bf16_t, WS_KK); const float* LOGF = WSP(float, WS_LOGF); const bf16_t* V = WSP(bf16_t, WS_V); const bf16_t* G = WSP(bf16_t, WS_G); bf16_t* OA = WSP(bf16_t, WS_OA);
    LAS unsigned char* lds = F.lds;
    int tid = F.tid; asm volatile("" : "+v"(tid));
    const int w = F.wave, lane = tid & 63, fr = lane & 15, g = lane >> 4;
    f32x4 S[8][NV];
#pragma unroll
    for (int kb = 0; kb < 8; ++kb)
#pragma unroll
        for (int nv = 0; nv < NV; ++nv) {
            if constexpr (INIT == 1) { const float* sp = s0 + (size_t)(16 * kb + 4 * g) * VD + (w * NV + nv) * 16 + fr;
                const float a0 = sp[0], a1 = sp[VD], a2 = sp[2 * VD], a3 = sp[3 * VD]; S[kb][nv] = (f32x4){a0, a1, a2, a3}; }
            else S[kb][nv] = (f32x4){0.f, 0.f, 0.f, 0.f};
        }
    if constexpr (INIT == 2) {
        for (int j = 0; j < nprev; ++j) {
            const f32x4* hp = (const f32x4*)(segH + (size_t)j * SEGSZ) + (size_t)w * (8 * NV) * 64 + lane; const float* dp = segD + j * 128 + 4 * g;
#pragma unroll
            for (int kb = 0; kb < 8; ++kb) { const f32x4 d4 = *(const f32x4*)(dp + 16 * kb);
#pragma unroll
                for (int nv = 0; nv < NV; ++nv) S[kb][nv] = S[kb][nv] * d4 + hp[(kb * NV + nv) * 64]; }
        }
    }
    f32x4 segsum = (f32x4){0.f, 0.f, 0.f, 0.f};
    for (int c0 = 0; c0 < T; c0 += 64) {
        {
            const int k4 = (tid & 31) * 4, ts = tid >> 5, t0 = 4 * ts;
            const size_t rbase = (size_t)(row0 + c0 + t0) * 512 + h * 128 + k4;
            f32x4 bl[4]; u32x2 qw[4], kw[4]; f32x4 run = (f32x4){0.f, 0.f, 0.f, 0.f};
#pragma unroll
            for (int i = 0; i < 4; ++i) { const bool ok = c0 + t0 + i < T; f32x4 lf = (f32x4){0.f, 0.f, 0.f, 0.f}; qw[i] = (u32x2){0u, 0u}; kw[i] = (u32x2){0u, 0u};
                if (ok) { lf = *(const f32x4*)(LOGF + rbase + (size_t)i * 512); if constexpr (FULL) qw[i] = *(const u32x2*)(Qh + rbase + (size_t)i * 512); kw[i] = *(const u32x2*)(KK + rbase + (size_t)i * 512); }
                run = run + lf; bl[i] = run; }
            *(LAS f32x4*)(lds + O_XS + (ts * 128 + k4) * 4) = run;
#pragma unroll
            for (int j = 0; j < 2 * NV; ++j) { const int chn = tid + 512 * j, s = chn / (VD / 8), cc = chn % (VD / 8); u32x4 val = (u32x4){0u, 0u, 0u, 0u};
                if (c0 + s < T) val = *(const u32x4*)(V + (size_t)(row0 + c0 + s) * LDV + h * VD + cc * 8);
                *(LAS u32x4*)(lds + O_VT + s * PV + cc * 16) = val; }
            __syncthreads();
            f32x4 pre = (f32x4){0.f, 0.f, 0.f, 0.f}, b31 = pre, bL = pre;
#pragma unroll
            for (int s = 0; s < 16; ++s) { const f32x4 x = *(const LAS f32x4*)(lds + O_XS + (s * 128 + k4) * 4); if (s < ts) pre = pre + x; if (s < 8) b31 = b31 + x; bL = bL + x; }
            f32x4 klv[4];
#pragma unroll
            for (int i = 0; i < 4; ++i) {
                const f32x4 b = pre + bl[i]; f32x4 k, eL;
                k[0] = bflo(kw[i].x); k[1] = bfhi(kw[i].x); k[2] = bflo(kw[i].y); k[3] = bfhi(kw[i].y);
#pragma unroll
                for (int c = 0; c < 4; ++c) eL[c] = fexp(bL[c] - b[c]);
                klv[i] = k * eL;
                if constexpr (FULL) {
                    f32x4 q, e0, em, ek;
                    q[0] = bflo(qw[i].x); q[1] = bfhi(qw[i].x); q[2] = bflo(qw[i].y); q[3] = bfhi(qw[i].y);
#pragma unroll
                    for (int c = 0; c < 4; ++c) { e0[c] = fexp(b[c]); em[c] = fexp(b[c] - b31[c]); ek[c] = fexp(b31[c] - b[c]); }
                    const f32x4 a0 = q * e0, a1 = q * em, a2 = k * ek;
                    const int ro = (t0 + i) * PQ + k4 * 2;
                    *(LAS u32x2*)(lds + O_QT0 + ro) = (u32x2){cvt_pk_bf16(a0[0], a0[1]), cvt_pk_bf16(a0[2], a0[3])};
                    *(LAS u32x2*)(lds + O_QH + ro) = (u32x2){cvt_pk_bf16(a1[0], a1[1]), cvt_pk_bf16(a1[2], a1[3])};
                    *(LAS u32x2*)(lds + O_KH + ro) = (u32x2){cvt_pk_bf16(a2[0], a2[1]), cvt_pk_bf16(a2[2], a2[3])};
                }
            }
#pragma unroll
            for (int c = 0; c < 4; ++c) *(LAS u32x2*)(lds + O_KLT + (k4 + c) * PK + t0 * 2) = (u32x2){cvt_pk_bf16(klv[0][c], klv[1][c]), cvt_pk_bf16(klv[2][c], klv[3][c])};
            if (ts == 0) { f32x4 d; d[0] = fexp(bL[0]); d[1] = fexp(bL[1]); d[2] = fexp(bL[2]); d[3] = fexp(bL[3]); *(LAS f32x4*)(lds + O_DEC + k4 * 4) = d; segsum = segsum + bL; }
            __syncthreads();
        }
        f32x4 Oo[4][NV];
        if constexpr (FULL) {
            bf16x8 sB[4][NV];
#pragma unroll
            for (int ks = 0; ks < 4; ++ks)
#pragma unroll
                for (int nv = 0; nv < NV; ++nv) sB[ks][nv] = pack_frag(S[2 * ks][nv], S[2 * ks + 1][nv]);
            bf16x8 vP[2][NV];
#pragma unroll
            for (int p = 0; p < 2; ++p)
#pragma unroll
                for (int nv = 0; nv < NV; ++nv) { const LAS unsigned char* a1 = lds + O_VT + (32 * p + 4 * g + (fr >> 2)) * PV + ((w * NV + nv) * 16 + 4 * (fr & 3)) * 2; vP[p][nv] = join_frag(tr_read(a1), tr_read(a1 + 16 * PV)); }
#pragma unroll
            for (int tb = 0; tb < 4; ++tb) {
                f32x4 X[4];
                {
                    bf16x8 bq[4];
#pragma unroll
                    for (int ks = 0; ks < 4; ++ks) bq[ks] = *(const LAS bf16x8*)(lds + O_QH + (16 * tb + fr) * PQ + ks * 64 + g * 16);
#pragma unroll
                    for (int sb = 0; sb < 4; ++sb) { X[sb] = (f32x4){0.f, 0.f, 0.f, 0.f};
                        if (sb <= tb) {
#pragma unroll
                            for (int ks = 0; ks < 4; ++ks) X[sb] = __builtin_amdgcn_mfma_f32_16x16x32_bf16(*(const LAS bf16x8*)(lds + O_KH + (16 * sb + fr) * PQ + ks * 64 + g * 16), bq[ks], X[sb], 0, 0, 0);
                            if (sb == tb) {
#pragma unroll
                                for (int i = 0; i < 4; ++i) if (4 * g + i > fr) X[sb][i] = 0.f; } } }
                }
#pragma unroll
                for (int nv = 0; nv < NV; ++nv) Oo[tb][nv] = (f32x4){0.f, 0.f, 0.f, 0.f};
#pragma unroll
                for (int p = 0; p < 2; ++p) if (p <= (tb >> 1)) {
                    const bf16x8 pf = pack_frag(X[2 * p], X[2 * p + 1]);
#pragma unroll
                    for (int nv = 0; nv < NV; ++nv) Oo[tb][nv] = __builtin_amdgcn_mfma_f32_16x16x32_bf16(pf, vP[p][nv], Oo[tb][nv], 0, 0, 0);
                }
#pragma unroll
                for (int ks = 0; ks < 4; ++ks) {
                    const LAS unsigned char* qa = lds + O_QT0 + (16 * tb + fr) * PQ + (32 * ks + 4 * g) * 2;
                    const u32x2 q0 = *(const LAS u32x2*)qa, q1 = *(const LAS u32x2*)(qa + 32);
                    const bf16x8 aq = __builtin_bit_cast(bf16x8, (u32x4){q0.x, q0.y, q1.x, q1.y});
#pragma unroll
                    for (int nv = 0; nv < NV; ++nv) Oo[tb][nv] = __builtin_amdgcn_mfma_f32_16x16x32_bf16(aq, sB[ks][nv], Oo[tb][nv], 0, 0, 0);
                }
                asm volatile("" ::: "memory");
            }
        }
        bf16x8 vN[2][NV];
#pragma unroll
        for (int p = 0; p < 2; ++p)
#pragma unroll
            for (int nv = 0; nv < NV; ++nv) { const LAS unsigned char* a2 = lds + O_VT + (32 * p + 8 * g + (fr >> 2)) * PV + ((w * NV + nv) * 16 + 4 * (fr & 3)) * 2; vN[p][nv] = join_frag(tr_read(a2), tr_read(a2 + 4 * PV)); }
#pragma unroll
        for (int kb = 0; kb < 8; ++kb) {
            const f32x4 d4 = *(const LAS f32x4*)(lds + O_DEC + (16 * kb + 4 * g) * 4);
#pragma unroll
            for (int nv = 0; nv < NV; ++nv) S[kb][nv] = S[kb][nv] * d4;
#pragma unroll
            for (int p = 0; p < 2; ++p) { const bf16x8 a = *(const LAS bf16x8*)(lds + O_KLT + (16 * kb + fr) * PK + p * 64 + g * 16);
#pragma unroll
                for (int nv = 0; nv < NV; ++nv) S[kb][nv] = __builtin_amdgcn_mfma_f32_16x16x32_bf16(a, vN[p][nv], S[kb][nv], 0, 0, 0); }
        }
        if constexpr (FULL) {
#pragma unroll
            for (int tb = 0; tb < 4; ++tb)
#pragma unroll
                for (int i = 0; i < 4; ++i) { float ss = 0.f;
#pragma unroll
                    for (int nv = 0; nv < NV; ++nv) ss += Oo[tb][nv][i] * Oo[tb][nv][i];
                    ss += __shfl_xor(ss, 1); ss += __shfl_xor(ss, 2); ss += __shfl_xor(ss, 4); ss += __shfl_xor(ss, 8);
                    if (fr == 0) ((LAS float*)(lds + O_NRM))[(16 * tb + 4 * g + i) * 8 + w] = ss; }
            __syncthreads();
#pragma unroll
            for (int tb = 0; tb < 4; ++tb)
#pragma unroll
                for (int i = 0; i < 4; ++i) { const int tl = 16 * tb + 4 * g + i; const LAS f32x4* np = (const LAS f32x4*)(lds + O_NRM + tl * 32); const f32x4 n0 = np[0], n1 = np[1];
                    const float rs = rsqrtf(((n0[0] + n0[1]) + (n0[2] + n0[3]) + (n1[0] + n1[1]) + (n1[2] + n1[3])) * (1.f / VD) + EPS);
                    if (c0 + tl < T) { int ri = row0 + c0 + tl; asm volatile("" : "+v"(ri)); const size_t r = (size_t)ri;
#pragma unroll
                        for (int nv = 0; nv < NV; ++nv) { const int v = (w * NV + nv) * 16 + fr; const float gt = bf2f(G[r * LDV + h * VD + v]);
                            OA[r * ldo + h * VD + v] = (bf16_t)(cvt_pk_bf16(Oo[tb][nv][i] * rs * nw[v] * gt, 0.f) & 0xffffu); } } }
        } else __syncthreads();
    }
    if constexpr (!FULL) {
        f32x4* hp = (f32x4*)segH + (size_t)w * (8 * NV) * 64 + lane;
#pragma unroll
        for (int kb = 0; kb < 8; ++kb)
#pragma unroll
            for (int nv = 0; nv < NV; ++nv) hp[(kb * NV + nv) * 64] = S[kb][nv];
        if ((tid >> 5) == 0) { f32x4 d; d[0] = fexp(segsum[0]); d[1] = fexp(segsum[1]); d[2] = fexp(segsum[2]); d[3] = fexp(segsum[3]); *(f32x4*)(segD + (tid & 31) * 4) = d; }
    } else if (sout) {
#pragma unroll
        for (int kb = 0; kb < 8; ++kb) {
            float* so = sout + (size_t)(16 * kb + 4 * g) * VD + w * NV * 16 + fr; asm volatile("" : "+v"(so));
#pragma unroll
            for (int nv = 0; nv < NV; ++nv)
#pragma unroll
                for (int i = 0; i < 4; ++i) so[i * VD + nv * 16] = S[kb][nv][i];
        }
    }
    __syncthreads();
}
constexpr int N_PHASES = 30;
__device__ __forceinline__ int queue_claim(Frame& F, unsigned* head) {
    __syncthreads();
    if (F.tid == 0) F.MISC[16] = __hip_atomic_fetch_add(head, 1u, __ATOMIC_RELAXED, __HIP_MEMORY_SCOPE_AGENT);
    __syncthreads();
    return (int)F.MISC[16];
}
__global__ void __launch_bounds__(512, 2) mega_fwd(Args args_byval) {
    KArgs args = (KArgs)__builtin_amdgcn_kernarg_segment_ptr(); (void)args_byval;
    extern __shared__ __attribute__((aligned(16))) unsigned char lds_raw[];
    Frame F;
    F.lds = (LAS unsigned char*)lds_raw; F.MISC = (volatile LAS unsigned*)(F.lds + MISC_OFF);
    F.tid = threadIdx.x; F.lane = F.tid & 63; F.wave = __builtin_amdgcn_readfirstlane(F.tid >> 6); F.G = gridDim.x; F.gw = blockIdx.x * 8 + F.wave; F.NGW = F.G * 8;
    F.ws = args->ws; F.ctl = (unsigned*)(args->ws + WS_CTL);
    for (int u = F.tid; u < (LDS_BYTES - MISC_OFF) / 4; u += 512) ((LAS unsigned*)(F.lds + MISC_OFF))[u] = 0u;
    __syncthreads();
    const int lo = args->ph_lo, hi = args->ph_hi;
    XcdBarrier bar; bar.bar = F.ctl + CW_BAR; bar.x = 0; bar.st = nullptr;
    if (hi - lo > 1) bar = xcd_barrier_post(F.ctl + CW_BAR, F.MISC + 8);
#ifdef MK_ONLY
#define INC(k, c) ((c) == MK_ONLY && lo <= (k) && (k) < hi)
#else
#define INC(k, c) (lo <= (k) && (k) < hi)
#endif
#define SEAM(k) do { if (hi > (k) + 1) xcd_barrier(bar); } while (0)

    const RowScale rsX{WSP(float, WS_SSQ), 16, 4, 1.f / 1024.f};
    const RowScale rsQ{WSP(float, WS_SSQCQ), 16, 3, 1.f / 384.f};
    const RowScale rsNone{nullptr, 0, 0, 0.f};

    if (INC(0, 0)) { asm volatile("" : "+s"(F.ws), "+s"(args)); p0_prologue(F, args); SEAM(0); }

    for (int l = 0; l < 4; ++l) {
        const int pb = 1 + 7 * l, eo = l >> 1;
        const float* resP = l == 0 ? IN_F(0) : WSP(float, WS_X); const float* resS = l == 0 ? IN_F(1) : WSP(float, WS_X) + (size_t)NP * D;
        if ((l & 1) == 0) {
            if (INC(pb, 1)) { asm volatile("" : "+s"(F.ws), "+s"(args));
                Gemm g{WSP(bf16_t, WS_XB), WSP(bf16_t, WS_WINE) + (size_t)eo * NE1 * 1024, 1024, 1024, NTOK, NE1, 1024}; StaticOrder S; S.init(NTOK, NE1, F.G, (int)blockIdx.x);
                EpiInEven E{WSP(bf16_t, WS_QH), WSP(bf16_t, WS_KK), WSP(float, WS_LOGF), WSP(bf16_t, WS_V), WSP(bf16_t, WS_G), WSP(float, WS_CKV), WSP(float, WS_KR), WSP(bf16_t, WS_CQ), WSP(float, WS_SSQCQ), WSP(float, WS_LBS) + eo * 512};
                gemm_phase<EpiInEven, true>(F.lds, g, S, E, rsX);
                SEAM(pb);
            }
            if (INC(pb + 1, 2)) { asm volatile("" : "+s"(F.ws), "+s"(args));
#ifndef MK_NOFIN
                finalize_rows(F, args, eo);
#endif
                Gemm g{WSP(bf16_t, WS_CQ), WSP(bf16_t, WS_WQ2) + (size_t)eo * NQ2 * 384, 384, 384, NTOK, NQ2, 384}; StaticOrder S; S.init(NTOK, NQ2, F.G, (int)blockIdx.x);
                EpiQ2 E{WSP(bf16_t, WS_QL), WSP(float, WS_ROPE)};
                gemm_phase<EpiQ2, true>(F.lds, g, S, E, rsQ);
                {
                    unsigned* head = F.ctl + CW_QUEUE + 64 * (l + 4 + 16 * args->qrep);
                    for (;;) { const int u = queue_claim(F, head); if (u >= 256) break; const int bh = u >> 3, seg = u & 7;
                        scan_unit<1, 0, false>(F, nullptr, nullptr, nullptr, WSP(float, WS_SEGH) + (size_t)(bh * 8 + seg) * 128 * 128, WSP(float, WS_SEGD) + (bh * 8 + seg) * 128, 0, KOE, (bh >> 2) * SEQ + seg * 256, 256, bh & 3); }
                }
                SEAM(pb + 1);
            }
            if (INC(pb + 2, 3)) { asm volatile("" : "+s"(F.ws), "+s"(args));
                unsigned* head = F.ctl + CW_QUEUE + 64 * (l + 16 * args->qrep);
                for (;;) {
                    const int u = queue_claim(F, head);
                    if (u >= 256 + 1024 + 128) break;
                    if (u < 256) { const int seg = 7 - (u >> 5), bh = u & 31;
                        scan_unit<1, 2, true>(F, IN_F(11) + eo * 128, nullptr, seg == 7 ? (args->out + OUT_HSP) + ((size_t)(eo * 32 + bh)) * 128 * 128 : nullptr,
                                              WSP(float, WS_SEGH) + (size_t)(bh * 8) * 128 * 128, WSP(float, WS_SEGD) + (bh * 8) * 128, seg, KOE, (bh >> 2) * SEQ + seg * 256, 256, bh & 3); }
                    else if (u < 256 + 1024) { const int j = u - 256, i = j >> 1;
                        if ((j & 1) == 0) attn_decode_unit(F, args, eo, i & 31, i >> 5);
                        else attn_prompt_unit(F, i & 7, 63 - (i >> 3)); }
                    else { const int j = u - 1280, bd = j >> 2, h = j & 3;
                        scan_unit<1, 1, true>(F, IN_F(11) + eo * 128, IN_F(3) + ((size_t)(eo * 32 + bd) * 4 + h) * 128 * 128, (args->out + OUT_HSS) + ((size_t)(eo * 32 + bd) * 4 + h) * 128 * 128, nullptr, nullptr, 0, KOE, NP + bd * DSEQ, DSEQ, h); }
                }
                SEAM(pb + 2);
            }
            if (INC(pb + 3, 4)) { asm volatile("" : "+s"(F.ws), "+s"(args)); attn_decode_combine(F); SEAM(pb + 3); }
            if (INC(pb + 4, 5)) { asm volatile("" : "+s"(F.ws), "+s"(args));
                Gemm g{WSP(bf16_t, WS_OA), WSP(bf16_t, WS_WOUTE) + (size_t)eo * 1024 * KOE, KOE, KOE, NTOK, 1024, KOE}; StaticOrder S; S.init(NTOK, 1024, F.G, (int)blockIdx.x);
                EpiOutRes E{resP, resS, WSP(float, WS_X), WSP(bf16_t, WS_XB), WSP(float, WS_SSQ)};
                gemm_phase<EpiOutRes, false>(F.lds, g, S, E, rsNone);
                SEAM(pb + 4);
            }
        } else {
            if (INC(pb, 6)) { asm volatile("" : "+s"(F.ws), "+s"(args));
                Gemm g{WSP(bf16_t, WS_XB), WSP(bf16_t, WS_WINO) + (size_t)eo * NO1 * 1024, 1024, 1024, NTOK, NO1, 1024}; StaticOrder S; S.init(NTOK, NO1, F.G, (int)blockIdx.x);
                EpiInOdd E{WSP(bf16_t, WS_QH), WSP(bf16_t, WS_KK), WSP(bf16_t, WS_V), WSP(bf16_t, WS_G), WSP(float, WS_LOGF), IN_F(20) + eo * 512};
                gemm_phase<EpiInOdd, true>(F.lds, g, S, E, rsX);
                SEAM(pb);
            }
            if (INC(pb + 1, 12)) { asm volatile("" : "+s"(F.ws), "+s"(args));
                unsigned* head = F.ctl + CW_QUEUE + 64 * (l + 4 + 16 * args->qrep);
                for (;;) { const int u = queue_claim(F, head); if (u >= 256) break; const int bh = u >> 3, seg = u & 7;
                    scan_unit<2, 0, false>(F, nullptr, nullptr, nullptr, WSP(float, WS_SEGH) + (size_t)(bh * 8 + seg) * 128 * 256, WSP(float, WS_SEGD) + (bh * 8 + seg) * 128, 0, 1024, (bh >> 2) * SEQ + seg * 256, 256, bh & 3); }
                SEAM(pb + 1);
            }
            if (INC(pb + 2, 7)) { asm volatile("" : "+s"(F.ws), "+s"(args));
                unsigned* head = F.ctl + CW_QUEUE + 64 * (l + 16 * args->qrep);
                for (;;) {
                    const int u = queue_claim(F, head);
                    if (u >= 256 + 128) break;
                    if (u < 256) { const int seg = 7 - (u >> 5), bh = u & 31;
                        scan_unit<2, 2, true>(F, IN_F(21) + eo * 256, nullptr, seg == 7 ? (args->out + OUT_GSP) + ((size_t)(eo * 32 + bh)) * 128 * 256 : nullptr,
                                              WSP(float, WS_SEGH) + (size_t)(bh * 8) * 128 * 256, WSP(float, WS_SEGD) + (bh * 8) * 128, seg, 1024, (bh >> 2) * SEQ + seg * 256, 256, bh & 3); }
                    else { const int j = u - 256, bd = j >> 2, h = j & 3;
                        scan_unit<2, 1, true>(F, IN_F(21) + eo * 256, IN_F(4) + ((size_t)(eo * 32 + bd) * 4 + h) * 128 * 256, (args->out + OUT_GSS) + ((size_t)(eo * 32 + bd) * 4 + h) * 128 * 256, nullptr, nullptr, 0, 1024, NP + bd * DSEQ, DSEQ, h); }
                }
                SEAM(pb + 2);
            }
            if (INC(pb + 4, 8)) { asm volatile("" : "+s"(F.ws), "+s"(args));
                Gemm g{WSP(bf16_t, WS_OA), WSP(bf16_t, WS_WOUTO) + (size_t)eo * 1024 * 1024, 1024, 1024, NTOK, 1024, 1024}; StaticOrder S; S.init(NTOK, 1024, F.G, (int)blockIdx.x);
                EpiOutRes E{resP, resS, WSP(float, WS_X), WSP(bf16_t, WS_XB), WSP(float, WS_SSQ)};
                gemm_phase<EpiOutRes, false>(F.lds, g, S, E, rsNone);
                SEAM(pb + 4);
            }
        }
        if (INC(pb + 5, 9)) { asm volatile("" : "+s"(F.ws), "+s"(args));
            Gemm g{WSP(bf16_t, WS_XB), WSP(bf16_t, WS_WUP) + (size_t)l * FF * 1024, 1024, 1024, NTOK, FF, 1024}; StaticOrder S; S.init(NTOK, FF, F.G, (int)blockIdx.x);
            EpiUp E{WSP(bf16_t, WS_FFB)};
            gemm_phase<EpiUp, true>(F.lds, g, S, E, rsX);
            SEAM(pb + 5);
        }
        if (INC(pb + 6, 10)) { asm volatile("" : "+s"(F.ws), "+s"(args));
            Gemm g{WSP(bf16_t, WS_FFB), WSP(bf16_t, WS_WDOWN) + (size_t)l * 1024 * FF, FF, FF, NTOK, 1024, FF}; StaticOrder S; S.init(NTOK, 1024, F.G, (int)blockIdx.x);
            EpiOutRes E{WSP(float, WS_X), WSP(float, WS_X) + (size_t)NP * D, WSP(float, WS_X), WSP(bf16_t, WS_XB), WSP(float, WS_SSQ)};
            gemm_phase<EpiOutRes, false>(F.lds, g, S, E, rsNone);
            SEAM(pb + 6);
        }
    }
    if (INC(29, 11)) { asm volatile("" : "+s"(F.ws), "+s"(args));
        const float* X = WSP(float, WS_X); const float* SSQ = WSP(float, WS_SSQ);
        for (int m = F.gw; m < NTOK; m += F.NGW) {
            const f32x4* sp = (const f32x4*)(SSQ + (size_t)m * 16); const f32x4 s0 = sp[0], s1 = sp[1], s2 = sp[2], s3 = sp[3];
            const float ss = ((s0[0] + s0[1]) + (s0[2] + s0[3])) + ((s1[0] + s1[1]) + (s1[2] + s1[3])) + ((s2[0] + s2[1]) + (s2[2] + s2[3])) + ((s3[0] + s3[1]) + (s3[2] + s3[3]));
            const float rs = rsqrtf(ss * (1.f / 1024.f) + EPS);
            float* od = m < NP ? (args->out + OUT_YP) + (size_t)m * D : (args->out + OUT_YS) + (size_t)(m - NP) * D;
#pragma unroll
            for (int j = 0; j < 4; ++j) { const int c = j * 256 + F.lane * 4; *(f32x4*)(od + c) = *(const f32x4*)(X + (size_t)m * D + c) * rs * *(const f32x4*)(IN_F(8) + c); }
        }
    }
#undef INC
#undef SEAM
}
#undef WSP
#undef IN_F
}

#ifndef MK_ONE_LAUNCH
#define MK_ONE_LAUNCH 0
#endif
static void mk_launch(void* const* d_in, void* d_out, void* d_ws, size_t ws_size, hipStream_t stream) {
    static int grid = 0;
    if (grid == 0) {
        int dev = 0, cus = 0, per_cu = 0;
        if (ws_size < mk::WS_END) { fprintf(stderr, "kernel_launch: workspace too small (%zu < %zu)\n", ws_size, (size_t)mk::WS_END); grid = -1; return; }
        if (hipGetDevice(&dev) != hipSuccess || hipDeviceGetAttribute(&cus, hipDeviceAttributeMultiprocessorCount, dev) != hipSuccess) { grid = -1; return; }
        if (hipFuncSetAttribute((const void*)mk::mega_fwd, hipFuncAttributeMaxDynamicSharedMemorySize, mk::LDS_BYTES) != hipSuccess) { fprintf(stderr, "kernel_launch: hipFuncSetAttribute failed\n"); grid = -1; return; }
        if (hipOccupancyMaxActiveBlocksPerMultiprocessor(&per_cu, (const void*)mk::mega_fwd, 512, mk::LDS_BYTES) != hipSuccess || per_cu < 1) { fprintf(stderr, "kernel_launch: occupancy query says %d blocks per CU\n", per_cu); }
        (void)hipGetLastError();
        grid = cus;
    }
    if (grid < 0) return;
    (void)hipMemsetAsync((char*)d_ws + mk::WS_CTL, 0, mk::CTL_BYTES, stream);
    mk::Args a{};
    for (int i = 0; i < 25; ++i) a.in[i] = d_in[i];
    a.out = (float*)d_out; a.ws = (unsigned char*)d_ws;
#if MK_ONE_LAUNCH
    a.ph_lo = 0; a.ph_hi = mk::N_PHASES;
    hipLaunchKernelGGL(mk::mega_fwd, dim3(grid), dim3(512), mk::LDS_BYTES, stream, a);
#else
    for (int p = 0; p < mk::N_PHASES; ++p) {
        int cls = p == 0 ? 0 : 11;
        if (p >= 1 && p < 29) { const int l = (p - 1) / 7, k = (p - 1) % 7; if ((l & 1) && k == 3) continue;
            static const int ce[7] = {1, 2, 3, 4, 5, 9, 10}, co[7] = {6, 12, 7, -1, 8, 9, 10}; cls = (l & 1) ? co[k] : ce[k]; }
        const int reps = 1 + ((MK_REPEAT >> cls) & 1);
        for (int r = 0; r < reps; ++r) { a.ph_lo = p; a.ph_hi = p + 1; a.qrep = r;
            hipLaunchKernelGGL(mk::mega_fwd, dim3(grid), dim3(512), mk::LDS_BYTES, stream, a); }
    }
#endif
}

extern "C" void kernel_launch(void* const* d_in, const int* in_sizes, int n_in, void* d_out, int out_size, void* d_ws, size_t ws_size, hipStream_t stream) {
    if (n_in != 25) { fprintf(stderr, "kernel_launch: unexpected n_in %d\n", n_in); return; }
    mk_launch(d_in, d_out, d_ws, ws_size, stream);
}
```

Before: 3.812 ms.

## Split-K the sample-row down-projection and fix up residual via dependency counters

The down-projection GEMM for the 256 sample rows (the last M tile) is split four ways along K across 16 workgroups that write fp32 partials. Before the next layer, a few workgroups sum the partials into the residual, recompute bf16 activations and sum-of-squares, and then publish a counter. GEMM tiles that consume those rows wait on the counter instead of a full barrier, and the final norm also folds in the partials. The aim is to shorten the tail, where one long K=4096 tile for the sample rows limits the phase. In exchange it adds extra partial-sum traffic, spin-waits, and write-through store helpers, and it removes the qrep probe path.

```diff
diff --git a/kernel.hip b/kernel.hip
--- a/kernel.hip
+++ b/kernel.hip
@@ -52,9 +52,11 @@
 constexpr size_t WS_PML = WS_PO + 32ull * NSE * 32 * 256 * 4;
 constexpr size_t WS_SEGH = WS_PML + 32ull * NSE * 32 * 2 * 4;
 constexpr size_t WS_SEGD = WS_SEGH + 32ull * 8 * 128 * 256 * 4;
-constexpr size_t WS_END = WS_SEGD + 32ull * 8 * 128 * 4;
+constexpr size_t WS_PQ = WS_SEGD + 32ull * 8 * 128 * 4;
+constexpr size_t WS_END = WS_PQ + 4ull * 256 * 1024 * 4;
 constexpr int CW_BAR = 4096;
 constexpr int CW_QUEUE = 16384;
+constexpr int CW_DEP = 24576;
 
 constexpr int RING_BYTES = 131072, PRO_BYTES = 8 * 17408  , SCL_OFF = PRO_BYTES  , MISC_OFF = SCL_OFF + 2048, LDS_BYTES = MISC_OFF + 2048;
 
@@ -72,6 +74,14 @@
     return v;
 }
 __device__ __forceinline__ int rope_idx(int row) { return row < NP ? (row & (SEQ - 1)) : SEQ + ((row - NP) & (DSEQ - 1)); }
+
+
+__device__ __forceinline__ void st_wt16(void* p, u32x4 v) { asm volatile("global_store_dwordx4 %0, %1, off sc1" :: "v"(p), "v"(v) : "memory"); }
+__device__ __forceinline__ void st_wt8(void* p, u32x2 v) { asm volatile("global_store_dwordx2 %0, %1, off sc1" :: "v"(p), "v"(v) : "memory"); }
+__device__ __forceinline__ void st_wt4(void* p, unsigned v) { asm volatile("global_store_dword %0, %1, off sc1" :: "v"(p), "v"(v) : "memory"); }
+__device__ __forceinline__ void st_wt2(void* p, unsigned v) { asm volatile("global_store_short %0, %1, off sc1" :: "v"(p), "v"(v) : "memory"); }
+template <bool WT> __device__ __forceinline__ void st16(void* p, u32x4 v) { if constexpr (WT) st_wt16(p, v); else *(u32x4*)p = v; }
+template <bool WT> __device__ __forceinline__ void st16f(void* p, f32x4 v) { st16<WT>(p, __builtin_bit_cast(u32x4, v)); }
 
 #define XB_TMO      128
 #define XB_XCNT(j)  (256  + 64 * (j))
@@ -134,13 +144,27 @@
     __syncthreads();
 }
 
+
+__device__ __forceinline__ void dep_publish(unsigned* cnt) {
+    asm volatile("s_waitcnt vmcnt(0)" ::: "memory");
+    __syncthreads();
+    if (threadIdx.x == 0) { __builtin_amdgcn_fence(__ATOMIC_RELEASE, "agent"); asm volatile("s_waitcnt vmcnt(0)" ::: "memory"); (void)xb_add(cnt, 1u); }
+}
+__device__ __forceinline__ void dep_wait(unsigned* cnt, unsigned need, unsigned* tmo) {
+    if (threadIdx.x == 0) { unsigned sp = 0;
+        while (xb_ld(cnt) < need) { __builtin_amdgcn_s_sleep(127); __builtin_amdgcn_s_sleep(127);
+            if ((++sp & 63u) == 0u) { if (xb_ld(tmo)) break; if (sp > (1u << 14)) { atomicAdd(tmo, 1u); break; } } }
+        __builtin_amdgcn_fence(__ATOMIC_ACQUIRE, "agent"); asm volatile("s_waitcnt vmcnt(0)" ::: "memory"); }
+    __syncthreads();
+}
+
 constexpr int BM = 256, BK = 64, HALF = 128, HTB = HALF * BK * 2, NXCD = 8, WGM = 8;
 __host__ __device__ __forceinline__ int lds_byte(int r, int c) { const int st = (r >> 4) * 2 + (c >> 5), rr = r & 15, cc = c & 31, ob = rr * 64 + cc * 2; return st * 1024 + (ob ^ (((ob >> 9) & 1) << 5)); }
 __host__ __device__ __forceinline__ void stage_rc(int b, int& R, int& C) { const int st = b / 1024, sb = b % 1024, swz = sb ^ (((sb >> 9) & 1) << 5); R = (st >> 1) * 16 + swz / 64; C = (st & 1) * 32 + (swz % 64) / 2; }
 __host__ __device__ __forceinline__ int perm32(int rho) { const int n = rho >> 4, i = rho & 15; return 8 * (i >> 2) + 4 * n + (i & 3); }
 struct Unit { int pm, pn, idx; };
 struct Gemm { const bf16_t* A; const bf16_t* Bt; int lda, ldb, M, N, K; };
-struct RowScale { const float* part; int stride, np4; float inv_n; };
+struct RowScale { const float* part; int stride, np4; float inv_n; unsigned* dep; unsigned need; unsigned* tmo; };
 struct StaticOrder {
     int nM, nN, nwg, G, c;
     __device__ void init(int M, int N, int G_, int c_) { nM = M / BM; nN = N / BM; nwg = nM * nN; G = G_; c = c_; }
@@ -154,6 +178,7 @@
 template <bool SCALE>
 __device__ __forceinline__ void rs_fill(LAS unsigned char* ldsbase, const RowScale& rs, const Unit& u, int tid) {
     if constexpr (SCALE) {
+        if (rs.dep && u.pm == 64) dep_wait(rs.dep, rs.need, rs.tmo);
         if (tid < 256) {
             const f32x4* p = (const f32x4*)(rs.part + (size_t)(u.pm * BM + tid) * rs.stride); float s = 0.f;
             for (int j = 0; j < rs.np4; ++j) { const f32x4 v = p[j]; s += (v[0] + v[1]) + (v[2] + v[3]); }
@@ -161,8 +186,9 @@
         }
     }
 }
-template <class Epi, bool SCALE>
-__device__ __forceinline__ void gemm_phase(LAS unsigned char* lds, const Gemm g, const StaticOrder& S, const Epi& E, const RowScale rs) {
+struct OneUnit { int pm, pn; __device__ bool next(int i, Unit& u) const { if (i) return false; u.pm = pm; u.pn = pn; u.idx = 0; return true; } };
+template <class Epi, bool SCALE, class Sched = StaticOrder>
+__device__ __forceinline__ void gemm_phase(LAS unsigned char* lds, const Gemm g, const Sched& S, const Epi& E, const RowScale rs) {
     int tid = threadIdx.x; asm volatile("" : "+v"(tid));
     const int wid = __builtin_amdgcn_readfirstlane(tid >> 6), lane = tid & 63, wr = wid >> 2, wc = wid & 3, fr = lane & 15, fq = lane >> 4;
     const int K = g.K, nt = K / BK;
@@ -257,7 +283,7 @@
 #define EPI_ROWS_BEGIN  _Pragma("unroll") for (int ai = 0; ai < 2; ++ai) _Pragma("unroll") for (int m = 0; m < 4; ++m) { \
         const int rl = ai * HALF + wr * 64 + m * 16 + fr; const int row = u.pm * BM + rl; (void)row;
 #define EPI_ROWS_END asm volatile("" ::: "memory"); }
-__device__ __forceinline__ void st_bf8(bf16_t* p, const f32x4 a, const f32x4 b) { u32x4 w; w.x = cvt_pk_bf16(a[0], a[1]); w.y = cvt_pk_bf16(a[2], a[3]); w.z = cvt_pk_bf16(b[0], b[1]); w.w = cvt_pk_bf16(b[2], b[3]); *(u32x4*)p = w; }
+template <bool WT = false> __device__ __forceinline__ void st_bf8(bf16_t* p, const f32x4 a, const f32x4 b) { u32x4 w; w.x = cvt_pk_bf16(a[0], a[1]); w.y = cvt_pk_bf16(a[2], a[3]); w.z = cvt_pk_bf16(b[0], b[1]); w.w = cvt_pk_bf16(b[2], b[3]); st16<WT>(p, w); }
 __device__ __forceinline__ float sq8(const f32x4 a, const f32x4 b) { return (a[0] * a[0] + a[1] * a[1]) + (a[2] * a[2] + a[3] * a[3]) + (b[0] * b[0] + b[1] * b[1]) + (b[2] * b[2] + b[3] * b[3]); }
 __device__ __forceinline__ float silu1(float x) { return x * frcp(1.f + fexp(-x)); }
 
@@ -331,7 +357,7 @@
         }
     }
 };
-struct EpiOutRes {
+template <bool WT> struct EpiOutRes {
     const float* resP; const float* resS; float* X; bf16_t* XB; float* SSQ;
     __device__ __forceinline__ void operator()(const f32x4 (&acc)[2][2][4][2], const Unit& u, int wr, int wc, int fr, int fq, const LAS float* scl) const {
         EPI_ROWS_BEGIN
@@ -341,16 +367,16 @@
             for (int bj = 0; bj < 2; ++bj) {
                 const int c = u.pn * BM + bj * HALF + wc * 32 + 8 * fq;
                 const f32x4 a = acc[ai][bj][m][0] + *(const f32x4*)(rr + c), b = acc[ai][bj][m][1] + *(const f32x4*)(rr + c + 4);
-                *(f32x4*)(X + (size_t)row * D + c) = a; *(f32x4*)(X + (size_t)row * D + c + 4) = b;
-                st_bf8(XB + (size_t)row * D + c, a, b);
+                st16f<WT>(X + (size_t)row * D + c, a); st16f<WT>(X + (size_t)row * D + c + 4, b);
+                st_bf8<WT>(XB + (size_t)row * D + c, a, b);
                 ss += sq8(a, b);
             }
             ss += __shfl_xor(ss, 16); ss += __shfl_xor(ss, 32);
-            if (fq == 0) SSQ[(size_t)row * 16 + u.pn * 4 + wc] = ss;
+            if (fq == 0) { if constexpr (WT) st_wt4(SSQ + (size_t)row * 16 + u.pn * 4 + wc, __float_as_uint(ss)); else SSQ[(size_t)row * 16 + u.pn * 4 + wc] = ss; }
         EPI_ROWS_END
     }
 };
-struct EpiUp {
+template <bool WT> struct EpiUp {
     bf16_t* FFB;
     __device__ __forceinline__ void operator()(const f32x4 (&acc)[2][2][4][2], const Unit& u, int wr, int wc, int fr, int fq, const LAS float* scl) const {
         EPI_ROWS_BEGIN
@@ -360,8 +386,17 @@
                 f32x4 a = acc[ai][bj][m][0] * s, b = acc[ai][bj][m][1] * s;
 #pragma unroll
                 for (int j = 0; j < 4; ++j) { const float x = fmaxf(a[j], 0.f), y = fmaxf(b[j], 0.f); a[j] = x * x; b[j] = y * y; }
-                st_bf8(FFB + (size_t)row * FF + u.pn * BM + bj * HALF + wc * 32 + 8 * fq, a, b);
-            }
+                st_bf8<WT>(FFB + (size_t)row * FF + u.pn * BM + bj * HALF + wc * 32 + 8 * fq, a, b);
+            }
+        EPI_ROWS_END
+    }
+};
+struct EpiPart {
+    float* P;
+    __device__ __forceinline__ void operator()(const f32x4 (&acc)[2][2][4][2], const Unit& u, int wr, int wc, int fr, int fq, const LAS float* scl) const {
+        EPI_ROWS_BEGIN
+#pragma unroll
+            for (int bj = 0; bj < 2; ++bj) { float* d = P + (size_t)(row - NP) * D + u.pn * BM + bj * HALF + wc * 32 + 8 * fq; *(f32x4*)d = acc[ai][bj][m][0]; *(f32x4*)(d + 4) = acc[ai][bj][m][1]; }
         EPI_ROWS_END
     }
 };
@@ -400,7 +435,8 @@
 typedef const __attribute__((address_space(4))) Args* KArgs;
 struct Frame {
     LAS unsigned char* lds; volatile LAS unsigned* MISC; unsigned* ctl; unsigned char* ws;
-    int tid, lane, wave, G, gw, NGW;
+    int wave, G, gw, NGW;
+    __device__ __forceinline__ int tid_() const { int t = (int)threadIdx.x; asm volatile("" : "+v"(t)); return t; }
 };
 #define IN_F(i) ((const float*)args->in[i])
 constexpr size_t OUT_YP = 0, OUT_YS = OUT_YP + (size_t)NP * D, OUT_MRP = OUT_YS + (size_t)NS * D, OUT_MRS = OUT_MRP + (size_t)2 * NP * LAT, OUT_HSP = OUT_MRS + (size_t)2 * NS * LAT,
@@ -449,19 +485,19 @@
 #ifndef MK_PROBE_PART
 #define MK_PROBE_PART 7
 #endif
-    const int part = args->qrep ? MK_PROBE_PART : 7;
+    const int part = 7;
     LAS float* scr = (LAS float*)(F.lds + F.wave * 17408);
     if (part & 1) for (int j = 0; j < 22; ++j) { const TJob J = get_job(F, args, j); const int nit = (J.K / 64) * (J.ncols / 64);
-        for (int it = F.gw; it < nit; it += F.NGW) transpose_item(J, it, scr, F.lane); }
+        for (int it = F.gw; it < nit; it += F.NGW) transpose_item(J, it, scr, (F.tid_() & 63)); }
     __syncthreads();
     LAS float* sm = (LAS float*)(F.lds);
     if (part & 2) for (int it = blockIdx.x; it < 512; it += F.G) {
         const int kind = it >> 8, r = it & 255, e = r >> 7, h = (r >> 5) & 3, c8 = r & 31;
         __syncthreads();
         if (kind == 0) {
-            for (int i = F.tid; i < 1024; i += 512) sm[i] = IN_F(15)[((size_t)((e * 4 + h) * 256 + c8 * 8 + (i >> 7))) * 128 + (i & 127)];
+            for (int i = F.tid_(); i < 1024; i += 512) sm[i] = IN_F(15)[((size_t)((e * 4 + h) * 256 + c8 * 8 + (i >> 7))) * 128 + (i & 127)];
             __syncthreads();
-            if (F.tid < 384) { const int k = F.tid; const f32x4* a = (const f32x4*)(IN_F(13) + (size_t)(e * 384 + k) * 768 + h * 192); float acc[8] = {};
+            if (F.tid_() < 384) { const int k = F.tid_(); const f32x4* a = (const f32x4*)(IN_F(13) + (size_t)(e * 384 + k) * 768 + h * 192); float acc[8] = {};
 #pragma unroll 8
                 for (int n4 = 0; n4 < 32; ++n4) { const f32x4 av = a[n4];
 #pragma unroll
@@ -470,9 +506,9 @@
 #pragma unroll
                 for (int c = 0; c < 8; ++c) dst[(size_t)c * 384] = (bf16_t)(cvt_pk_bf16(acc[c] * gq, 0.f) & 0xffffu); }
         } else {
-            for (int i = F.tid; i < 1024; i += 512) sm[i] = IN_F(16)[((size_t)((e * 4 + h) * 256 + c8 * 8 + (i >> 7))) * 128 + (i & 127)];
+            for (int i = F.tid_(); i < 1024; i += 512) sm[i] = IN_F(16)[((size_t)((e * 4 + h) * 256 + c8 * 8 + (i >> 7))) * 128 + (i & 127)];
             __syncthreads();
-            for (int n = F.tid; n < 1024; n += 512) { const float* wo = IN_F(17) + ((size_t)e * 1024 + 512 + h * 128) * 1024 + n; float acc[8] = {};
+            for (int n = F.tid_(); n < 1024; n += 512) { const float* wo = IN_F(17) + ((size_t)e * 1024 + 512 + h * 128) * 1024 + n; float acc[8] = {};
 #pragma unroll 16
                 for (int v = 0; v < 128; ++v) { const float x = wo[(size_t)v * 1024];
 #pragma unroll
@@ -482,7 +518,7 @@
         }
     }
     if (!(part & 4)) return;
-    const int gt = blockIdx.x * 512 + F.tid, NT = F.G * 512;
+    const int gt = blockIdx.x * 512 + F.tid_(), NT = F.G * 512;
     for (int idx = gt; idx < 2 * 256 * 384; idx += NT) {
         const int k = idx % 384, cc = (idx / 384) & 255, e = idx / (384 * 256), hh = cc >> 6, w6 = cc & 63, g = w6 >> 3, i = w6 & 7, sj = i < 4 ? 4 * g + i : 32 + 4 * g + (i - 4);
         const float v = IN_F(13)[(size_t)(e * 384 + k) * 768 + hh * 192 + 128 + sj] * IN_F(12)[e * 384 + k] * QSCALE;
@@ -508,16 +544,16 @@
     for (int m = F.gw; m < NTOK; m += F.NGW) {
         const float* xr = m < NP ? IN_F(0) + (size_t)m * D : IN_F(1) + (size_t)(m - NP) * D; float s = 0.f;
 #pragma unroll
-        for (int j = 0; j < 4; ++j) { const f32x4 v = *(const f32x4*)(xr + j * 256 + F.lane * 4); s += (v[0] * v[0] + v[1] * v[1]) + (v[2] * v[2] + v[3] * v[3]);
-            u32x2 w; w.x = cvt_pk_bf16(v[0], v[1]); w.y = cvt_pk_bf16(v[2], v[3]); *(u32x2*)(WSP(bf16_t, WS_XB) + (size_t)m * D + j * 256 + F.lane * 4) = w; }
+        for (int j = 0; j < 4; ++j) { const f32x4 v = *(const f32x4*)(xr + j * 256 + (F.tid_() & 63) * 4); s += (v[0] * v[0] + v[1] * v[1]) + (v[2] * v[2] + v[3] * v[3]);
+            u32x2 w; w.x = cvt_pk_bf16(v[0], v[1]); w.y = cvt_pk_bf16(v[2], v[3]); *(u32x2*)(WSP(bf16_t, WS_XB) + (size_t)m * D + j * 256 + (F.tid_() & 63) * 4) = w; }
         s = wave_sum(s);
-        if (F.lane < 16) WSP(float, WS_SSQ)[(size_t)m * 16 + F.lane] = F.lane == 0 ? s : 0.f;
+        if ((F.tid_() & 63) < 16) WSP(float, WS_SSQ)[(size_t)m * 16 + (F.tid_() & 63)] = (F.tid_() & 63) == 0 ? s : 0.f;
     }
 }
 
 __device__ __forceinline__ void finalize_rows(Frame& F, KArgs args, int e) {
     const float* CKV = WSP(float, WS_CKV); const float* KR = WSP(float, WS_KR); bf16_t* KVL = WSP(bf16_t, WS_KVL); const float* rope = WSP(float, WS_ROPE);
-    int lane_ = F.lane; asm volatile("" : "+v"(lane_));
+    int lane_ = (F.tid_() & 63); asm volatile("" : "+v"(lane_));
     const f32x4 w4 = *(const f32x4*)(IN_F(14) + e * 256 + lane_ * 4);
     for (int r = F.gw; r < NTOK; r += F.NGW) {
         const f32x4 v = *(const f32x4*)(CKV + (size_t)r * 256 + lane_ * 4);
@@ -533,6 +569,22 @@
     }
 }
 
+
+__device__ __forceinline__ void sample_fixup(Frame& F, int r0, int r1) {
+    float* X = WSP(float, WS_X); bf16_t* XB = WSP(bf16_t, WS_XB); float* SSQ = WSP(float, WS_SSQ); const float* PQ = WSP(float, WS_PQ);
+    const int lane = F.tid_() & 63;
+    for (int r = r0 + F.wave; r < r1; r += 8) { float ss = 0.f;
+#pragma unroll
+        for (int j = 0; j < 4; ++j) { const int c = j * 256 + lane * 4; const size_t po = (size_t)(r - NP) * D + c;
+            f32x4 v = *(const f32x4*)(X + (size_t)r * D + c);
+#pragma unroll
+            for (int q = 0; q < 4; ++q) v = v + *(const f32x4*)(PQ + (size_t)q * 256 * D + po);
+            *(f32x4*)(X + (size_t)r * D + c) = v; u32x2 w; w.x = cvt_pk_bf16(v[0], v[1]); w.y = cvt_pk_bf16(v[2], v[3]); *(u32x2*)(XB + (size_t)r * D + c) = w;
+            ss += (v[0] * v[0] + v[1] * v[1]) + (v[2] * v[2] + v[3] * v[3]); }
+        ss = wave_sum(ss);
+        if (lane < 16) SSQ[(size_t)r * 16 + lane] = lane == 0 ? ss : 0.f; }
+}
+
 constexpr int KP = 656, KT_BYTES = 64 * KP;
 #define NEG_INF (-__builtin_inff())
 __device__ __forceinline__ s16x4 tr_read(const LAS unsigned char* p) { return __builtin_amdgcn_ds_read_tr16_b64_v4i16((LAS s16x4*)p); }
@@ -578,7 +630,7 @@
 }
 __device__ __forceinline__ void attn_prompt_unit(Frame& F, int b, int qb) {
     const bf16_t* KVL = WSP(bf16_t, WS_KVL); const bf16_t* QL = WSP(bf16_t, WS_QL); bf16_t* OA = WSP(bf16_t, WS_OA);
-    int tid_ = F.tid; asm volatile("" : "+v"(tid_));
+    int tid_ = F.tid_(); asm volatile("" : "+v"(tid_));
     const int w = F.wave, lane = tid_ & 63, fr = lane & 15, g = lane >> 4, h = w & 3, half = w >> 2;
     const int pos = 32 * qb + 16 * half + fr, row = b * SEQ + pos;
     bf16x8 qf[10];
@@ -612,7 +664,7 @@
 __device__ __forceinline__ void attn_decode_unit(Frame& F, KArgs args, int e, int bd, int sp) {
     const bf16_t* KVL = WSP(bf16_t, WS_KVL); const bf16_t* QL = WSP(bf16_t, WS_QL); float* PO = WSP(float, WS_PO); float* PML = WSP(float, WS_PML);
     const float* cache = IN_F(2) + (size_t)e * NPHYS * PAGE * LAT;
-    int tid_ = F.tid; asm volatile("" : "+v"(tid_));
+    int tid_ = F.tid_(); asm volatile("" : "+v"(tid_));
     const int w = F.wave, lane = tid_ & 63, fr = lane & 15, g = lane >> 4, rg = w & 1, kh = (w >> 1) & 1, ch = w >> 2;
     const int rr = 16 * rg + fr, td = rr >> 2, h = rr & 3, row = NP + bd * DSEQ + td;
     bf16x8 qf[10];
@@ -652,20 +704,20 @@
     for (int cb = 0; cb < 8; ++cb) *(f32x4*)(PO + pr * 256 + 128 * ch + 16 * cb + 4 * g) = O[cb];
     if (ch == 0 && g == 0) { PML[pr * 2] = m; PML[pr * 2 + 1] = l; }
 }
-__device__ __forceinline__ void attn_decode_combine(Frame& F) {
+__device__ __forceinline__ void attn_decode_combine(Frame& F, int r0, int r1, int wstart, int wstride) {
     const float* PO = WSP(float, WS_PO); const float* PML = WSP(float, WS_PML); bf16_t* OA = WSP(bf16_t, WS_OA);
-    for (int r = F.gw; r < 32 * 32; r += F.NGW) {
+    for (int r = r0 + wstart; r < r1; r += wstride) {
         const int bd = r >> 5, rr = r & 31, td = rr >> 2, h = rr & 3;
         float mm = NEG_INF, ll = 0.f;
-        if (F.lane < NSE) { const size_t pr = ((size_t)(bd * NSE + F.lane) * 32 + rr); mm = PML[pr * 2]; ll = PML[pr * 2 + 1]; }
+        if ((F.tid_() & 63) < NSE) { const size_t pr = ((size_t)(bd * NSE + (F.tid_() & 63)) * 32 + rr); mm = PML[pr * 2]; ll = PML[pr * 2 + 1]; }
         float M = mm;
 #pragma unroll
         for (int o = 1; o < 64; o <<= 1) M = fmaxf(M, __shfl_xor(M, o));
-        const float wgt = (F.lane < NSE) ? fexp2(mm - M) : 0.f; const float L = wave_sum(wgt * ll);
+        const float wgt = ((F.tid_() & 63) < NSE) ? fexp2(mm - M) : 0.f; const float L = wave_sum(wgt * ll);
         f32x4 acc = (f32x4){0.f, 0.f, 0.f, 0.f};
-        for (int se = 0; se < NSE; ++se) { const float ws_ = __shfl(wgt, se); acc = acc + *(const f32x4*)(PO + ((size_t)(bd * NSE + se) * 32 + rr) * 256 + F.lane * 4) * ws_; }
+        for (int se = 0; se < NSE; ++se) { const float ws_ = __shfl(wgt, se); acc = acc + *(const f32x4*)(PO + ((size_t)(bd * NSE + se) * 32 + rr) * 256 + (F.tid_() & 63) * 4) * ws_; }
         const float inv = 1.f / L; u32x2 wv; wv.x = cvt_pk_bf16(acc[0] * inv, acc[1] * inv); wv.y = cvt_pk_bf16(acc[2] * inv, acc[3] * inv);
-        *(u32x2*)(OA + (size_t)(NP + bd * DSEQ + td) * KOE + 512 + h * 256 + F.lane * 4) = wv;
+        *(u32x2*)(OA + (size_t)(NP + bd * DSEQ + td) * KOE + 512 + h * 256 + (F.tid_() & 63) * 4) = wv;
     }
 }
 
@@ -677,7 +729,7 @@
     static_assert(O_NRM + 2048 <= RING_BYTES, "scan LDS");
     const bf16_t* Qh = WSP(bf16_t, WS_QH); const bf16_t* KK = WSP(bf16_t, WS_KK); const float* LOGF = WSP(float, WS_LOGF); const bf16_t* V = WSP(bf16_t, WS_V); const bf16_t* G = WSP(bf16_t, WS_G); bf16_t* OA = WSP(bf16_t, WS_OA);
     LAS unsigned char* lds = F.lds;
-    int tid = F.tid; asm volatile("" : "+v"(tid));
+    int tid = F.tid_(); asm volatile("" : "+v"(tid));
     const int w = F.wave, lane = tid & 63, fr = lane & 15, g = lane >> 4;
     f32x4 S[8][NV];
 #pragma unroll
@@ -821,7 +873,8 @@
                     if (c0 + tl < T) { int ri = row0 + c0 + tl; asm volatile("" : "+v"(ri)); const size_t r = (size_t)ri;
 #pragma unroll
                         for (int nv = 0; nv < NV; ++nv) { const int v = (w * NV + nv) * 16 + fr; const float gt = bf2f(G[r * LDV + h * VD + v]);
-                            OA[r * ldo + h * VD + v] = (bf16_t)(cvt_pk_bf16(Oo[tb][nv][i] * rs * nw[v] * gt, 0.f) & 0xffffu); } } }
+                            const unsigned ov = cvt_pk_bf16(Oo[tb][nv][i] * rs * nw[v] * gt, 0.f);
+                            OA[r * ldo + h * VD + v] = (bf16_t)(ov & 0xffffu); } } }
         } else __syncthreads();
     }
     if constexpr (!FULL) {
@@ -846,61 +899,63 @@
 constexpr int N_PHASES = 30;
 __device__ __forceinline__ int queue_claim(Frame& F, unsigned* head) {
     __syncthreads();
-    if (F.tid == 0) F.MISC[16] = __hip_atomic_fetch_add(head, 1u, __ATOMIC_RELAXED, __HIP_MEMORY_SCOPE_AGENT);
+    if (F.tid_() == 0) F.MISC[16] = __hip_atomic_fetch_add(head, 1u, __ATOMIC_RELAXED, __HIP_MEMORY_SCOPE_AGENT);
     __syncthreads();
     return (int)F.MISC[16];
 }
+__device__ __forceinline__ bool phase_in(int k, int lo, int hi) { asm volatile("" : "+s"(k)); return lo <= k && k < hi; }
 __global__ void __launch_bounds__(512, 2) mega_fwd(Args args_byval) {
     KArgs args = (KArgs)__builtin_amdgcn_kernarg_segment_ptr(); (void)args_byval;
     extern __shared__ __attribute__((aligned(16))) unsigned char lds_raw[];
     Frame F;
     F.lds = (LAS unsigned char*)lds_raw; F.MISC = (volatile LAS unsigned*)(F.lds + MISC_OFF);
-    F.tid = threadIdx.x; F.lane = F.tid & 63; F.wave = __builtin_amdgcn_readfirstlane(F.tid >> 6); F.G = gridDim.x; F.gw = blockIdx.x * 8 + F.wave; F.NGW = F.G * 8;
+    F.wave = __builtin_amdgcn_readfirstlane(F.tid_() >> 6); F.G = gridDim.x; F.gw = blockIdx.x * 8 + F.wave; F.NGW = F.G * 8;
     F.ws = args->ws; F.ctl = (unsigned*)(args->ws + WS_CTL);
-    for (int u = F.tid; u < (LDS_BYTES - MISC_OFF) / 4; u += 512) ((LAS unsigned*)(F.lds + MISC_OFF))[u] = 0u;
+    for (int u = F.tid_(); u < (LDS_BYTES - MISC_OFF) / 4; u += 512) ((LAS unsigned*)(F.lds + MISC_OFF))[u] = 0u;
     __syncthreads();
     const int lo = args->ph_lo, hi = args->ph_hi;
     XcdBarrier bar; bar.bar = F.ctl + CW_BAR; bar.x = 0; bar.st = nullptr;
     if (hi - lo > 1) bar = xcd_barrier_post(F.ctl + CW_BAR, F.MISC + 8);
 #ifdef MK_ONLY
-#define INC(k, c) ((c) == MK_ONLY && lo <= (k) && (k) < hi)
+#define INC(k, c) ((c) == MK_ONLY && phase_in((k), lo, hi))
 #else
-#define INC(k, c) (lo <= (k) && (k) < hi)
+#define INC(k, c) phase_in((k), lo, hi)
 #endif
 #define SEAM(k) do { if (hi > (k) + 1) xcd_barrier(bar); } while (0)
 
-    const RowScale rsX{WSP(float, WS_SSQ), 16, 4, 1.f / 1024.f};
-    const RowScale rsQ{WSP(float, WS_SSQCQ), 16, 3, 1.f / 384.f};
-    const RowScale rsNone{nullptr, 0, 0, 0.f};
+    const RowScale rsX{WSP(float, WS_SSQ), 16, 4, 1.f / 1024.f, nullptr, 0u, nullptr};
+    const RowScale rsQ{WSP(float, WS_SSQCQ), 16, 3, 1.f / 384.f, nullptr, 0u, nullptr};
+    const RowScale rsNone{nullptr, 0, 0, 0.f, nullptr, 0u, nullptr};
 
     if (INC(0, 0)) { asm volatile("" : "+s"(F.ws), "+s"(args)); p0_prologue(F, args); SEAM(0); }
 
     for (int l = 0; l < 4; ++l) {
         const int pb = 1 + 7 * l, eo = l >> 1;
         const float* resP = l == 0 ? IN_F(0) : WSP(float, WS_X); const float* resS = l == 0 ? IN_F(1) : WSP(float, WS_X) + (size_t)NP * D;
+        unsigned* depl = F.ctl + CW_DEP + 64 * 4 * l; unsigned* tmo = F.ctl + CW_BAR + XB_TMO;
+        const RowScale rsXd{WSP(float, WS_SSQ), 16, 4, 1.f / 1024.f, l > 0 ? depl : nullptr, 4u, tmo};
         if ((l & 1) == 0) {
             if (INC(pb, 1)) { asm volatile("" : "+s"(F.ws), "+s"(args));
+                if (l > 0 && blockIdx.x < 4) { sample_fixup(F, NP + 64 * blockIdx.x, NP + 64 * blockIdx.x + 64); dep_publish(depl); }
                 Gemm g{WSP(bf16_t, WS_XB), WSP(bf16_t, WS_WINE) + (size_t)eo * NE1 * 1024, 1024, 1024, NTOK, NE1, 1024}; StaticOrder S; S.init(NTOK, NE1, F.G, (int)blockIdx.x);
                 EpiInEven E{WSP(bf16_t, WS_QH), WSP(bf16_t, WS_KK), WSP(float, WS_LOGF), WSP(bf16_t, WS_V), WSP(bf16_t, WS_G), WSP(float, WS_CKV), WSP(float, WS_KR), WSP(bf16_t, WS_CQ), WSP(float, WS_SSQCQ), WSP(float, WS_LBS) + eo * 512};
-                gemm_phase<EpiInEven, true>(F.lds, g, S, E, rsX);
+                gemm_phase<EpiInEven, true>(F.lds, g, S, E, rsXd);
                 SEAM(pb);
             }
             if (INC(pb + 1, 2)) { asm volatile("" : "+s"(F.ws), "+s"(args));
-#ifndef MK_NOFIN
                 finalize_rows(F, args, eo);
-#endif
                 Gemm g{WSP(bf16_t, WS_CQ), WSP(bf16_t, WS_WQ2) + (size_t)eo * NQ2 * 384, 384, 384, NTOK, NQ2, 384}; StaticOrder S; S.init(NTOK, NQ2, F.G, (int)blockIdx.x);
                 EpiQ2 E{WSP(bf16_t, WS_QL), WSP(float, WS_ROPE)};
                 gemm_phase<EpiQ2, true>(F.lds, g, S, E, rsQ);
                 {
-                    unsigned* head = F.ctl + CW_QUEUE + 64 * (l + 4 + 16 * args->qrep);
+                    unsigned* head = F.ctl + CW_QUEUE + 64 * (l + 4);
                     for (;;) { const int u = queue_claim(F, head); if (u >= 256) break; const int bh = u >> 3, seg = u & 7;
                         scan_unit<1, 0, false>(F, nullptr, nullptr, nullptr, WSP(float, WS_SEGH) + (size_t)(bh * 8 + seg) * 128 * 128, WSP(float, WS_SEGD) + (bh * 8 + seg) * 128, 0, KOE, (bh >> 2) * SEQ + seg * 256, 256, bh & 3); }
                 }
                 SEAM(pb + 1);
             }
             if (INC(pb + 2, 3)) { asm volatile("" : "+s"(F.ws), "+s"(args));
-                unsigned* head = F.ctl + CW_QUEUE + 64 * (l + 16 * args->qrep);
+                unsigned* head = F.ctl + CW_QUEUE + 64 * l;
                 for (;;) {
                     const int u = queue_claim(F, head);
                     if (u >= 256 + 1024 + 128) break;
@@ -915,28 +970,29 @@
                 }
                 SEAM(pb + 2);
             }
-            if (INC(pb + 3, 4)) { asm volatile("" : "+s"(F.ws), "+s"(args)); attn_decode_combine(F); SEAM(pb + 3); }
+            if (INC(pb + 3, 4)) { asm volatile("" : "+s"(F.ws), "+s"(args)); attn_decode_combine(F, 0, 1024, F.gw, F.NGW); SEAM(pb + 3); }
             if (INC(pb + 4, 5)) { asm volatile("" : "+s"(F.ws), "+s"(args));
                 Gemm g{WSP(bf16_t, WS_OA), WSP(bf16_t, WS_WOUTE) + (size_t)eo * 1024 * KOE, KOE, KOE, NTOK, 1024, KOE}; StaticOrder S; S.init(NTOK, 1024, F.G, (int)blockIdx.x);
-                EpiOutRes E{resP, resS, WSP(float, WS_X), WSP(bf16_t, WS_XB), WSP(float, WS_SSQ)};
-                gemm_phase<EpiOutRes, false>(F.lds, g, S, E, rsNone);
+                EpiOutRes<false> E{resP, resS, WSP(float, WS_X), WSP(bf16_t, WS_XB), WSP(float, WS_SSQ)};
+                gemm_phase<EpiOutRes<false>, false>(F.lds, g, S, E, rsNone);
                 SEAM(pb + 4);
             }
         } else {
             if (INC(pb, 6)) { asm volatile("" : "+s"(F.ws), "+s"(args));
+                if (blockIdx.x < 4) { sample_fixup(F, NP + 64 * blockIdx.x, NP + 64 * blockIdx.x + 64); dep_publish(depl); }
                 Gemm g{WSP(bf16_t, WS_XB), WSP(bf16_t, WS_WINO) + (size_t)eo * NO1 * 1024, 1024, 1024, NTOK, NO1, 1024}; StaticOrder S; S.init(NTOK, NO1, F.G, (int)blockIdx.x);
                 EpiInOdd E{WSP(bf16_t, WS_QH), WSP(bf16_t, WS_KK), WSP(bf16_t, WS_V), WSP(bf16_t, WS_G), WSP(float, WS_LOGF), IN_F(20) + eo * 512};
-                gemm_phase<EpiInOdd, true>(F.lds, g, S, E, rsX);
+                gemm_phase<EpiInOdd, true>(F.lds, g, S, E, rsXd);
                 SEAM(pb);
             }
             if (INC(pb + 1, 12)) { asm volatile("" : "+s"(F.ws), "+s"(args));
-                unsigned* head = F.ctl + CW_QUEUE + 64 * (l + 4 + 16 * args->qrep);
+                unsigned* head = F.ctl + CW_QUEUE + 64 * (l + 4);
                 for (;;) { const int u = queue_claim(F, head); if (u >= 256) break; const int bh = u >> 3, seg = u & 7;
                     scan_unit<2, 0, false>(F, nullptr, nullptr, nullptr, WSP(float, WS_SEGH) + (size_t)(bh * 8 + seg) * 128 * 256, WSP(float, WS_SEGD) + (bh * 8 + seg) * 128, 0, 1024, (bh >> 2) * SEQ + seg * 256, 256, bh & 3); }
                 SEAM(pb + 1);
             }
             if (INC(pb + 2, 7)) { asm volatile("" : "+s"(F.ws), "+s"(args));
-                unsigned* head = F.ctl + CW_QUEUE + 64 * (l + 16 * args->qrep);
+                unsigned* head = F.ctl + CW_QUEUE + 64 * l;
                 for (;;) {
                     const int u = queue_claim(F, head);
                     if (u >= 256 + 128) break;
@@ -950,33 +1006,51 @@
             }
             if (INC(pb + 4, 8)) { asm volatile("" : "+s"(F.ws), "+s"(args));
                 Gemm g{WSP(bf16_t, WS_OA), WSP(bf16_t, WS_WOUTO) + (size_t)eo * 1024 * 1024, 1024, 1024, NTOK, 1024, 1024}; StaticOrder S; S.init(NTOK, 1024, F.G, (int)blockIdx.x);
-                EpiOutRes E{resP, resS, WSP(float, WS_X), WSP(bf16_t, WS_XB), WSP(float, WS_SSQ)};
-                gemm_phase<EpiOutRes, false>(F.lds, g, S, E, rsNone);
+                EpiOutRes<false> E{resP, resS, WSP(float, WS_X), WSP(bf16_t, WS_XB), WSP(float, WS_SSQ)};
+                gemm_phase<EpiOutRes<false>, false>(F.lds, g, S, E, rsNone);
                 SEAM(pb + 4);
             }
         }
         if (INC(pb + 5, 9)) { asm volatile("" : "+s"(F.ws), "+s"(args));
             Gemm g{WSP(bf16_t, WS_XB), WSP(bf16_t, WS_WUP) + (size_t)l * FF * 1024, 1024, 1024, NTOK, FF, 1024}; StaticOrder S; S.init(NTOK, FF, F.G, (int)blockIdx.x);
-            EpiUp E{WSP(bf16_t, WS_FFB)};
-            gemm_phase<EpiUp, true>(F.lds, g, S, E, rsX);
+            EpiUp<false> E{WSP(bf16_t, WS_FFB)};
+            gemm_phase<EpiUp<false>, true>(F.lds, g, S, E, rsX);
             SEAM(pb + 5);
         }
         if (INC(pb + 6, 10)) { asm volatile("" : "+s"(F.ws), "+s"(args));
-            Gemm g{WSP(bf16_t, WS_FFB), WSP(bf16_t, WS_WDOWN) + (size_t)l * 1024 * FF, FF, FF, NTOK, 1024, FF}; StaticOrder S; S.init(NTOK, 1024, F.G, (int)blockIdx.x);
-            EpiOutRes E{WSP(float, WS_X), WSP(float, WS_X) + (size_t)NP * D, WSP(float, WS_X), WSP(bf16_t, WS_XB), WSP(float, WS_SSQ)};
-            gemm_phase<EpiOutRes, false>(F.lds, g, S, E, rsNone);
+            {
+                Gemm g{WSP(bf16_t, WS_FFB), WSP(bf16_t, WS_WDOWN) + (size_t)l * 1024 * FF, FF, FF, NP, 1024, FF}; StaticOrder S; S.init(NP, 1024, F.G, (int)blockIdx.x);
+                EpiOutRes<false> E{WSP(float, WS_X), WSP(float, WS_X) + (size_t)NP * D, WSP(float, WS_X), WSP(bf16_t, WS_XB), WSP(float, WS_SSQ)};
+                gemm_phase<EpiOutRes<false>, false>(F.lds, g, S, E, rsNone);
+            }
+            if (blockIdx.x < 16) {
+                const int kq = blockIdx.x & 3, pn = blockIdx.x >> 2;
+                Gemm g{WSP(bf16_t, WS_FFB) + kq * 1024, WSP(bf16_t, WS_WDOWN) + (size_t)l * 1024 * FF + kq * 1024, FF, FF, NTOK, 1024, 1024}; OneUnit S{64, pn};
+                EpiPart E{WSP(float, WS_PQ) + (size_t)kq * 256 * D};
+                gemm_phase<EpiPart, false, OneUnit>(F.lds, g, S, E, rsNone);
+            }
             SEAM(pb + 6);
         }
     }
     if (INC(29, 11)) { asm volatile("" : "+s"(F.ws), "+s"(args));
-        const float* X = WSP(float, WS_X); const float* SSQ = WSP(float, WS_SSQ);
+        const float* X = WSP(float, WS_X); const float* SSQ = WSP(float, WS_SSQ); const float* PQ = WSP(float, WS_PQ); const int lane = F.tid_() & 63;
         for (int m = F.gw; m < NTOK; m += F.NGW) {
-            const f32x4* sp = (const f32x4*)(SSQ + (size_t)m * 16); const f32x4 s0 = sp[0], s1 = sp[1], s2 = sp[2], s3 = sp[3];
-            const float ss = ((s0[0] + s0[1]) + (s0[2] + s0[3])) + ((s1[0] + s1[1]) + (s1[2] + s1[3])) + ((s2[0] + s2[1]) + (s2[2] + s2[3])) + ((s3[0] + s3[1]) + (s3[2] + s3[3]));
+            f32x4 v[4]; float ss = 0.f;
+#pragma unroll
+            for (int j = 0; j < 4; ++j) v[j] = *(const f32x4*)(X + (size_t)m * D + j * 256 + lane * 4);
+            if (m < NP) { const f32x4* sp = (const f32x4*)(SSQ + (size_t)m * 16); const f32x4 s0 = sp[0], s1 = sp[1], s2 = sp[2], s3 = sp[3];
+                ss = ((s0[0] + s0[1]) + (s0[2] + s0[3])) + ((s1[0] + s1[1]) + (s1[2] + s1[3])) + ((s2[0] + s2[1]) + (s2[2] + s2[3])) + ((s3[0] + s3[1]) + (s3[2] + s3[3])); }
+            else {
+#pragma unroll
+                for (int j = 0; j < 4; ++j) {
+#pragma unroll
+                    for (int q = 0; q < 4; ++q) v[j] = v[j] + *(const f32x4*)(PQ + (size_t)q * 256 * D + (size_t)(m - NP) * D + j * 256 + lane * 4);
+                    ss += (v[j][0] * v[j][0] + v[j][1] * v[j][1]) + (v[j][2] * v[j][2] + v[j][3] * v[j][3]); }
+                ss = wave_sum(ss); }
             const float rs = rsqrtf(ss * (1.f / 1024.f) + EPS);
             float* od = m < NP ? (args->out + OUT_YP) + (size_t)m * D : (args->out + OUT_YS) + (size_t)(m - NP) * D;
 #pragma unroll
-            for (int j = 0; j < 4; ++j) { const int c = j * 256 + F.lane * 4; *(f32x4*)(od + c) = *(const f32x4*)(X + (size_t)m * D + c) * rs * *(const f32x4*)(IN_F(8) + c); }
+            for (int j = 0; j < 4; ++j) { const int c = j * 256 + lane * 4; *(f32x4*)(od + c) = v[j] * rs * *(const f32x4*)(IN_F(8) + c); }
         }
     }
 #undef INC
```

Measured after the change: 3.668 ms. 1.04x faster.
